# Kernel optimization log

Measured on AMD Instinct MI355X. Metric: run time of the kernel, lower is better.

Reference implementation:

```python
"""One inference step of a one-layer hybrid decoder (parallel retention + short gated convolution head groups, memory cross-attention, SwiGLU FFN), applied to a prompt group and a sample group that share the same weights.

Inputs:
  x_prompt    (BATCH, SEQ, D_MODEL)        new sequences, positions 0..SEQ-1
  x_sample    (DEC_BATCH, DEC_SEQ, D_MODEL) new tokens, positions PAST_LEN..PAST_LEN+DEC_SEQ-1
  mem_prompt  (BATCH, N_MEM, D_MODEL)      memory tokens of the prompt requests
  state_ret   (DEPTH, DEC_BATCH, RET_HEADS, RET_DIM, RET_DIM)  retention state after PAST_LEN tokens
  state_conv  (DEPTH, DEC_BATCH, CONV_K-1, CONV_WIDTH)        last 2 conv-input rows
  cache_mem_k (DEPTH, DEC_BATCH, N_MEM, XA_HEADS, XA_DIM)     memory keys of the sample requests
  cache_mem_v (DEPTH, DEC_BATCH, N_MEM, XA_HEADS, XA_DIM)     memory values of the sample requests
  weights (leading DEPTH axis except final_g)

Output tuple:
  (y_prompt        (BATCH, SEQ, D_MODEL),
   y_sample        (DEC_BATCH, DEC_SEQ, D_MODEL),
   state_ret_prompt  (DEPTH, BATCH, RET_HEADS, RET_DIM, RET_DIM),
   state_ret_sample  (DEPTH, DEC_BATCH, RET_HEADS, RET_DIM, RET_DIM),
   state_conv_prompt (DEPTH, BATCH, CONV_K-1, CONV_WIDTH),
   state_conv_sample (DEPTH, DEC_BATCH, CONV_K-1, CONV_WIDTH),
   cache_mem_k_prompt (DEPTH, BATCH, N_MEM, XA_HEADS, XA_DIM),
   cache_mem_v_prompt (DEPTH, BATCH, N_MEM, XA_HEADS, XA_DIM))
"""
import jax, jax.numpy as jnp
from jax import lax

D_MODEL = 2048
BATCH = 4
SEQ = 2048
DEPTH = 1
DEC_BATCH = 128
DEC_SEQ = 8
PAST_LEN = 16384

MIX_WIDTH = D_MODEL
RET_WIDTH = MIX_WIDTH // 2
CONV_WIDTH = MIX_WIDTH - RET_WIDTH
RET_HEADS = 8
RET_DIM = RET_WIDTH // RET_HEADS
RET_CHUNK = 128
CONV_K = 3
ROPE_BASE = 10000.0
N_MEM = 256
XA_HEADS = 4
XA_DIM = D_MODEL // XA_HEADS
D_FF = -(-8 * D_MODEL // (3 * 256)) * 256
IN_COLS = 4 * RET_WIDTH + 3 * CONV_WIDTH
RMS_EPS = 1e-6
GN_EPS = 1e-5


def rmsnorm(x, g):
    xf = x.astype(jnp.float32)
    y = xf * lax.rsqrt(jnp.mean(xf * xf, axis=-1, keepdims=True) + RMS_EPS)
    return (y * g.astype(jnp.float32)).astype(x.dtype)


def rotary(x, pos):
    half = x.shape[-1] // 2
    inv = ROPE_BASE ** (-jnp.arange(half, dtype=jnp.float32) / half)
    ang = pos.astype(jnp.float32)[:, None] * inv[None, :]
    cos = jnp.cos(ang)[None, :, None, :]
    sin = jnp.sin(ang)[None, :, None, :]
    x1, x2 = x[..., :half], x[..., half:]
    return jnp.concatenate([x1 * cos - x2 * sin, x1 * sin + x2 * cos], axis=-1)


def retention(q, k, v, s0):
    """Chunkwise-recurrent multi-scale retention, exact w.r.t. the per-token recurrence
    S_n = gamma S_{n-1} + k_n^T v_n, o_n = q_n S_n.
    q, k, v: (B, T, H, D) float32; s0: (B, H, D, D) float32."""
    B, T, H, D = q.shape
    L = RET_CHUNK if T % RET_CHUNK == 0 else T
    n = T // L
    lg = jnp.log(1.0 - 2.0 ** (-5.0 - jnp.arange(H, dtype=jnp.float32)))
    idx = jnp.arange(L, dtype=jnp.float32)
    rel = idx[:, None] - idx[None, :]
    dmask = jnp.exp(jnp.where(rel[None] >= 0, rel[None] * lg[:, None, None], -jnp.inf))
    q_dec = jnp.exp((idx + 1.0)[:, None] * lg[None, :])
    k_dec = jnp.exp((L - 1.0 - idx)[:, None] * lg[None, :])
    chunk_dec = jnp.exp(L * lg)

    def to_chunks(t):
        return jnp.moveaxis(t.reshape(B, n, L, H, D), 1, 0)

    def step(s, inp):
        qc, kc, vc = inp
        scores = jnp.einsum('blhd,bmhd->bhlm', qc, kc) * dmask[None]
        inner = jnp.einsum('bhlm,bmhd->blhd', scores, vc)
        cross = jnp.einsum('blhd,bhde->blhe', qc, s) * q_dec[None, :, :, None]
        s_new = s * chunk_dec[None, :, None, None] + jnp.einsum(
            'blhd,blhe->bhde', kc * k_dec[None, :, :, None], vc)
        return s_new, inner + cross

    s_fin, out = lax.scan(step, s0, (to_chunks(q), to_chunks(k), to_chunks(v)))
    out = jnp.moveaxis(out, 0, 1).reshape(B, T, H, D)
    return out, s_fin


def mixer_sublayer(x, pos, s0, conv_buf, ln_g, w_in, conv_w, gn_g, w_out):
    """Pre-norm parallel head groups: retention (RET_WIDTH) || short gated conv (CONV_WIDTH)."""
    B, T, _ = x.shape
    h = rmsnorm(x, ln_g)
    z = h @ w_in
    R, C = RET_WIDTH, CONV_WIDTH
    q, k, v, g, bg, cg, hin = jnp.split(
        z, [R, 2 * R, 3 * R, 4 * R, 4 * R + C, 4 * R + 2 * C], axis=-1)
    q = rotary(q.astype(jnp.float32).reshape(B, T, RET_HEADS, RET_DIM), pos)
    k = rotary(k.astype(jnp.float32).reshape(B, T, RET_HEADS, RET_DIM), pos) * (RET_DIM ** -0.5)
    v = v.astype(jnp.float32).reshape(B, T, RET_HEADS, RET_DIM)
    o, s_new = retention(q, k, v, s0.astype(jnp.float32))
    mu = jnp.mean(o, axis=-1, keepdims=True)
    var = jnp.mean(jnp.square(o - mu), axis=-1, keepdims=True)
    on = ((o - mu) * lax.rsqrt(var + GN_EPS)).reshape(B, T, R) * gn_g.astype(jnp.float32)
    ret_out = (jax.nn.silu(g.astype(jnp.float32)) * on).astype(x.dtype)
    u = cg * hin
    u_pad = jnp.concatenate([conv_buf.astype(u.dtype), u], axis=1)
    conv = (conv_w[0] * u_pad[:, :T] + conv_w[1] * u_pad[:, 1:T + 1]
            + conv_w[2] * u_pad[:, 2:T + 2])
    conv_out = bg * conv
    new_buf = u_pad[:, -(CONV_K - 1):]
    mix = jnp.concatenate([ret_out, conv_out], axis=-1) @ w_out
    return x + mix, s_new, new_buf


def memory_kv(mem, ln_mem_g, w_mk, w_mv):
    B, N, _ = mem.shape
    hm = rmsnorm(mem, ln_mem_g)
    mk = (hm @ w_mk).reshape(B, N, XA_HEADS, XA_DIM)
    mv = (hm @ w_mv).reshape(B, N, XA_HEADS, XA_DIM)
    return mk, mv


def memory_xattn_sublayer(x, ln_g, w_xq, w_xo, mk, mv):
    B, T, _ = x.shape
    h = rmsnorm(x, ln_g)
    q = (h @ w_xq).reshape(B, T, XA_HEADS, XA_DIM).astype(jnp.float32)
    s = jnp.einsum('bthd,bnhd->bhtn', q, mk.astype(jnp.float32)) * (XA_DIM ** -0.5)
    p = jax.nn.softmax(s, axis=-1)
    o = jnp.einsum('bhtn,bnhd->bthd', p, mv.astype(jnp.float32)).reshape(B, T, D_MODEL)
    return x + o.astype(x.dtype) @ w_xo


def ffn_sublayer(x, ln_g, w_gate, w_up, w_down):
    h = rmsnorm(x, ln_g)
    return x + (jax.nn.silu(h @ w_gate) * (h @ w_up)) @ w_down


def setup_inputs(seed: int = 0) -> dict:
    key = jax.random.key(seed)
    ks = jax.random.split(key, 24)
    f32 = jnp.float32

    def nrm(k, shape, scale=1.0):
        return jax.random.normal(k, shape, f32) * scale

    def gain(k, shape):
        return 1.0 + 0.05 * jax.random.normal(k, shape, f32)

    return {
        "x_prompt": nrm(ks[0], (BATCH, SEQ, D_MODEL)),
        "x_sample": nrm(ks[1], (DEC_BATCH, DEC_SEQ, D_MODEL)),
        "mem_prompt": nrm(ks[2], (BATCH, N_MEM, D_MODEL)),
        "state_ret": nrm(ks[3], (DEPTH, DEC_BATCH, RET_HEADS, RET_DIM, RET_DIM)),
        "state_conv": nrm(ks[4], (DEPTH, DEC_BATCH, CONV_K - 1, CONV_WIDTH)),
        "cache_mem_k": nrm(ks[5], (DEPTH, DEC_BATCH, N_MEM, XA_HEADS, XA_DIM)),
        "cache_mem_v": nrm(ks[6], (DEPTH, DEC_BATCH, N_MEM, XA_HEADS, XA_DIM)),
        "ln_mix_g": gain(ks[7], (DEPTH, D_MODEL)),
        "w_in": nrm(ks[8], (DEPTH, D_MODEL, IN_COLS), D_MODEL ** -0.5),
        "conv_w": nrm(ks[9], (DEPTH, CONV_K, CONV_WIDTH), CONV_K ** -0.5),
        "ret_gn_g": gain(ks[10], (DEPTH, RET_WIDTH)),
        "w_mix_out": nrm(ks[11], (DEPTH, MIX_WIDTH, D_MODEL), MIX_WIDTH ** -0.5),
        "ln_mem_g": gain(ks[12], (DEPTH, D_MODEL)),
        "ln_xa_g": gain(ks[13], (DEPTH, D_MODEL)),
        "w_xq": nrm(ks[14], (DEPTH, D_MODEL, D_MODEL), D_MODEL ** -0.5),
        "w_mk": nrm(ks[15], (DEPTH, D_MODEL, D_MODEL), D_MODEL ** -0.5),
        "w_mv": nrm(ks[16], (DEPTH, D_MODEL, D_MODEL), D_MODEL ** -0.5),
        "w_xo": nrm(ks[17], (DEPTH, D_MODEL, D_MODEL), D_MODEL ** -0.5),
        "ln_ffn_g": gain(ks[18], (DEPTH, D_MODEL)),
        "w_gate": nrm(ks[19], (DEPTH, D_MODEL, D_FF), D_MODEL ** -0.5),
        "w_up": nrm(ks[20], (DEPTH, D_MODEL, D_FF), D_MODEL ** -0.5),
        "w_down": nrm(ks[21], (DEPTH, D_FF, D_MODEL), D_FF ** -0.5),
        "final_g": gain(ks[22], (D_MODEL,)),
    }


def reference(x_prompt, x_sample, mem_prompt, state_ret, state_conv, cache_mem_k, cache_mem_v,
              ln_mix_g, w_in, conv_w, ret_gn_g, w_mix_out, ln_mem_g, ln_xa_g, w_xq, w_mk, w_mv,
              w_xo, ln_ffn_g, w_gate, w_up, w_down, final_g):
    Bp, Tp, _ = x_prompt.shape
    Bs, Ts, _ = x_sample.shape
    pos_p = jnp.arange(Tp, dtype=jnp.int32)
    pos_s = PAST_LEN + jnp.arange(Ts, dtype=jnp.int32)
    yp, ys = x_prompt, x_sample
    ret_p, ret_s, conv_p, conv_s, mk_p_all, mv_p_all = [], [], [], [], [], []
    for l in range(DEPTH):
        s0_p = jnp.zeros((Bp, RET_HEADS, RET_DIM, RET_DIM), jnp.float32)
        buf0_p = jnp.zeros((Bp, CONV_K - 1, CONV_WIDTH), x_prompt.dtype)
        yp, sp, cp = mixer_sublayer(yp, pos_p, s0_p, buf0_p, ln_mix_g[l], w_in[l], conv_w[l],
                                    ret_gn_g[l], w_mix_out[l])
        ys, ss, cs = mixer_sublayer(ys, pos_s, state_ret[l], state_conv[l], ln_mix_g[l], w_in[l],
                                    conv_w[l], ret_gn_g[l], w_mix_out[l])
        mk_p, mv_p = memory_kv(mem_prompt, ln_mem_g[l], w_mk[l], w_mv[l])
        yp = memory_xattn_sublayer(yp, ln_xa_g[l], w_xq[l], w_xo[l], mk_p, mv_p)
        ys = memory_xattn_sublayer(ys, ln_xa_g[l], w_xq[l], w_xo[l], cache_mem_k[l], cache_mem_v[l])
        yp = ffn_sublayer(yp, ln_ffn_g[l], w_gate[l], w_up[l], w_down[l])
        ys = ffn_sublayer(ys, ln_ffn_g[l], w_gate[l], w_up[l], w_down[l])
        ret_p.append(sp)
        ret_s.append(ss)
        conv_p.append(cp)
        conv_s.append(cs)
        mk_p_all.append(mk_p)
        mv_p_all.append(mv_p)
    y_prompt = rmsnorm(yp, final_g)
    y_sample = rmsnorm(ys, final_g)
    state_ret_prompt = jnp.stack(ret_p)
    state_ret_sample = jnp.stack(ret_s)
    state_conv_prompt = jnp.stack(conv_p)
    state_conv_sample = jnp.stack(conv_s)
    cache_mem_k_prompt = jnp.stack(mk_p_all)
    cache_mem_v_prompt = jnp.stack(mv_p_all)
    return (y_prompt, y_sample, state_ret_prompt, state_ret_sample, state_conv_prompt,
            state_conv_sample, cache_mem_k_prompt, cache_mem_v_prompt)
```

## Files before the change

### kernel.hip

```cpp
#include <hip/hip_runtime.h>
#include <hip/hip_cooperative_groups.h>
#include <cstdio>
#include <cstdint>
namespace cg = cooperative_groups;

#define LAS __attribute__((address_space(3)))
typedef unsigned short bf16_t;
typedef short bf16x8 __attribute__((ext_vector_type(8)));
typedef float f32x4 __attribute__((ext_vector_type(4)));
typedef float f32x2 __attribute__((ext_vector_type(2)));
typedef unsigned u32x4 __attribute__((ext_vector_type(4)));
typedef unsigned u32x2 __attribute__((ext_vector_type(2)));

constexpr int DM = 2048, TP = 2048, BP = 4, MP = BP * TP, BS = 128, TS = 8, MS = BS * TS, MT = MP + MS;
constexpr int INC = 7168, RH = 8, RD = 128, NMEM = 256, XH = 4, XD = 512, DFF = 5632, PAST = 16384;
constexpr int ZQ = 0, ZK = 1024, ZV = 2048, ZG = 3072, ZBG = 4096, ZCG = 5120, ZHIN = 6144;
constexpr float RMS_EPS = 1e-6f, GN_EPS = 1e-5f;
constexpr float QSCALE = 0.04419417382415922f * 1.4426950408889634f;
constexpr float KSCALE = 0.08838834764831845f;
constexpr size_t O_Y = 0, O_SRP = (size_t)MT * DM, O_SRS = O_SRP + (size_t)BP * RH * RD * RD, O_SCP = O_SRS + (size_t)BS * RH * RD * RD,
                 O_SCS = O_SCP + (size_t)BP * 2 * 1024, O_MK = O_SCS + (size_t)BS * 2 * 1024, O_MV = O_MK + (size_t)BP * NMEM * DM;
constexpr size_t MiB = 1u << 20;
constexpr size_t WS_CTL = 0, WS_ROPE = 1 * MiB, WS_WIN = 4 * MiB, WS_WMO = WS_WIN + 28 * MiB, WS_WXQ = WS_WMO + 8 * MiB, WS_WXO = WS_WXQ + 8 * MiB,
                 WS_WMKV = WS_WXO + 8 * MiB, WS_WGU = WS_WMKV + 16 * MiB, WS_WD = WS_WGU + 44 * MiB, WS_H1 = WS_WD + 22 * MiB, WS_HM = WS_H1 + 36 * MiB,
                 WS_Z = WS_HM + 4 * MiB, WS_MIX = WS_Z + 126 * MiB, WS_X = WS_MIX + 36 * MiB, WS_X1B = WS_X + 72 * MiB, WS_Q = WS_X1B + 36 * MiB,
                 WS_P = WS_Q + 36 * MiB, WS_AO = WS_P + 16 * MiB, WS_X2B = WS_AO + 36 * MiB, WS_HFF = WS_X2B + 36 * MiB, WS_KV = WS_HFF + 99 * MiB,
                 WS_MKB = WS_KV + 32 * MiB, WS_VT = WS_MKB + 4 * MiB, WS_END = WS_VT + 4 * MiB;
constexpr int CW_SSQ1 = 0, CW_SSQ2 = 16384, CW_SSQ3 = 32768, CW_ATT = 49152, CW_N = 49152 + 64, CW_BAR = 65536;
constexpr size_t CTL_ZERO_BYTES = 512 * 1024;
constexpr int LDS_BYTES = 147456;
constexpr int NTHR = 512;

__device__ __forceinline__ unsigned f2bf(float f) { unsigned u = __builtin_bit_cast(unsigned, f); return (u + 0x7fffu + ((u >> 16) & 1u)) >> 16; }
__device__ __forceinline__ float bf2f(unsigned short h) { return __builtin_bit_cast(float, (unsigned)h << 16); }
typedef __bf16 bf16x2_t __attribute__((ext_vector_type(2)));
__device__ __forceinline__ unsigned pk2(float lo, float hi) { const f32x2 v = {lo, hi}; const bf16x2_t b = __builtin_convertvector(v, bf16x2_t); return __builtin_bit_cast(unsigned, b); }
__device__ __forceinline__ float bflo(unsigned w) { return __builtin_bit_cast(float, w << 16); }
__device__ __forceinline__ float bfhi(unsigned w) { return __builtin_bit_cast(float, w & 0xffff0000u); }
__device__ __forceinline__ float wave_sum(float v) {
#pragma unroll
    for (int o = 1; o < 64; o <<= 1) v += __shfl_xor(v, o);
    return v;
}
__device__ __forceinline__ float wave_max(float v) {
#pragma unroll
    for (int o = 1; o < 64; o <<= 1) v = fmaxf(v, __shfl_xor(v, o));
    return v;
}
__device__ __forceinline__ float silu_f(float x) { return x * __builtin_amdgcn_rcpf(1.0f + __builtin_amdgcn_exp2f(-1.4426950408889634f * x)); }
#define LDS_WAIT() asm volatile("s_waitcnt lgkmcnt(0)" ::: "memory")

namespace pg8 {
constexpr int BM = 256, BK = 64, HALF = 128, HTB = HALF * BK * 2, STAGE_BYTES = 8 * HTB, NXCD = 8, WGM = 8;
__host__ __device__ __forceinline__ int lds_byte(int r, int c) { const int st = (r >> 4) * 2 + (c >> 5), rr = r & 15, cc = c & 31, ob = rr * 64 + cc * 2; return st * 1024 + (ob ^ (((ob >> 9) & 1) << 5)); }
__host__ __device__ __forceinline__ void stage_rc(int b, int& R, int& C) { const int st = b / 1024, sb = b % 1024, swz = sb ^ (((sb >> 9) & 1) << 5); R = (st >> 1) * 16 + swz / 64; C = (st & 1) * 32 + (swz % 64) / 2; }
__host__ __device__ __forceinline__ int perm32(int rho) { const int n = rho >> 4, i = rho & 15; return 8 * (i >> 2) + 4 * n + (i & 3); }

struct Unit { int pm, pn; };
struct Gemm { const bf16_t* A; const bf16_t* Bt; int lda, ldb, K; };

struct StaticOrder {
    int nM, nN, nwg, G, c;
    __device__ void init(int M, int N, int G_, int c_) { nM = M / BM; nN = N / BM; nwg = nM * nN; G = G_; c = c_; }
    __device__ bool next(int i, Unit& u) const {
        const long L = (long)i * G + c; if (L >= nwg) return false;
        int wgid = (int)L; { const int q = nwg / NXCD, r = nwg % NXCD, xcd = wgid % NXCD, off = wgid / NXCD; wgid = (xcd < r ? xcd * (q + 1) : r * (q + 1) + (xcd - r) * q) + off; }
        const int nig = WGM * nN, gid = wgid / nig, fm = gid * WGM, gsz = (nM - fm) < WGM ? (nM - fm) : WGM;
        u.pm = fm + ((wgid % nig) % gsz); u.pn = (wgid % nig) / gsz; return true;
    }
};
struct ListOrder {
    int pm, pn0, n;
    __device__ bool next(int i, Unit& u) const { if (i >= n) return false; u.pm = pm; u.pn = pn0 + i; return true; }
};

template <class Epi, class Sched, bool ALIGN_EPI>
__device__ __forceinline__ void gemm_phase(LAS unsigned char* lds, const Gemm g, const Sched& S, const Epi& E) {
    const int tid = threadIdx.x, wid = __builtin_amdgcn_readfirstlane(tid >> 6), lane = tid & 63, wr = wid >> 2, wc = wid & 3, fr = lane & 15, fq = lane >> 4;
    int Kop = g.K; asm volatile("" : "+s"(Kop));
    const int K = Kop, nt = K / BK;
    unsigned voffA[2], voffB[2];
#pragma unroll
    for (int i = 0; i < 2; ++i) { int R, C; stage_rc(tid * 16 + i * 8192, R, C); const int Rb = Epi::PERM ? ((R & ~31) + perm32(R & 31)) : R;
        voffA[i] = (unsigned)(R * g.lda + C) * 2u; voffB[i] = (unsigned)(Rb * g.ldb + C) * 2u; }
    const size_t kstep = (size_t)(BK * 2);
    const size_t hstepA = (size_t)HALF * g.lda * 2, hstepB = (size_t)HALF * g.ldb * 2;
    const size_t tstepA = 2 * hstepA, tstepB = 2 * hstepB;
    const unsigned ldsw = (unsigned)wid * 1024u;
    const int aoff = lds_byte(wr * 64 + fr, fq * 8), boff = lds_byte(wc * 32 + fr, fq * 8);
#define PG8_SA(b, h) (((b) * 2 + (h)) * HTB)
#define PG8_SB(b, h) ((4 + (b) * 2 + (h)) * HTB)
#define PG8_STAGE(bufoff, gbase, voff) do { _Pragma("unroll") for (int _i = 0; _i < 2; ++_i) \
        __builtin_amdgcn_global_load_lds((const unsigned*)((const char*)(gbase) + (voff)[_i]), (LAS unsigned*)(lds + (bufoff) + ldsw + _i * 8192), 16, 0, 0); } while (0)
#define PG8_LDA(dst, b, h) do { _Pragma("unroll") for (int m = 0; m < 4; ++m) _Pragma("unroll") for (int k = 0; k < 2; ++k) dst[m][k] = *(const LAS bf16x8*)(lds + PG8_SA(b, h) + aoff + m * 2048 + k * 1024); } while (0)
#define PG8_LDB(dst, b, h) do { _Pragma("unroll") for (int n = 0; n < 2; ++n) _Pragma("unroll") for (int k = 0; k < 2; ++k) dst[n][k] = *(const LAS bf16x8*)(lds + PG8_SB(b, h) + boff + n * 2048 + k * 1024); } while (0)
#define PG8_MMA(ai, bj, At, Bt) do { __builtin_amdgcn_s_setprio(1); _Pragma("unroll") for (int m = 0; m < 4; ++m) _Pragma("unroll") for (int n = 0; n < 2; ++n) _Pragma("unroll") for (int k = 0; k < 2; ++k) \
        acc[ai][bj][m][n] = __builtin_amdgcn_mfma_f32_16x16x32_bf16(Bt[n][k], At[m][k], acc[ai][bj][m][n], 0, 0, 0); __builtin_amdgcn_s_setprio(0); } while (0)
#define PG8_WAIT_V(n) asm volatile("s_waitcnt vmcnt(" #n ")" ::: "memory")
#define PG8_WAIT_L(n) asm volatile("s_waitcnt lgkmcnt(" #n ")" ::: "memory")
#define PG8_BAR __builtin_amdgcn_s_barrier()
#define PG8_SCHED __builtin_amdgcn_sched_barrier(0)
    Unit cur, nxt; int ui = 0;
    if (!S.next(0, cur)) return;
    f32x4 acc[2][2][4][2];
#pragma unroll
    for (int a = 0; a < 2; ++a)
#pragma unroll
        for (int b = 0; b < 2; ++b)
#pragma unroll
            for (int m = 0; m < 4; ++m)
#pragma unroll
                for (int n = 0; n < 2; ++n) acc[a][b][m][n] = (f32x4){0.f, 0.f, 0.f, 0.f};
    bf16x8 At[4][2], B0[2][2], B1[2][2];
    const char* cA = (const char*)g.A + (size_t)cur.pm * tstepA; const char* cB = (const char*)g.Bt + (size_t)cur.pn * tstepB;
    PG8_STAGE(PG8_SB(0, 0), cB, voffB); PG8_STAGE(PG8_SB(0, 1), cB + hstepB, voffB); PG8_STAGE(PG8_SA(0, 0), cA, voffA); PG8_STAGE(PG8_SA(0, 1), cA + hstepA, voffA);
    if (wr == 1) PG8_BAR;
    PG8_WAIT_V(2); PG8_BAR;
    PG8_STAGE(PG8_SB(1, 0), cB + kstep, voffB); PG8_STAGE(PG8_SA(1, 0), cA + kstep, voffA); PG8_STAGE(PG8_SB(1, 1), cB + hstepB + kstep, voffB);
    PG8_WAIT_V(6); PG8_BAR;
    for (;;) {
        const bool has_next = S.next(ui + 1, nxt);
        const char* nA = has_next ? (const char*)g.A + (size_t)nxt.pm * tstepA : cA; const char* nB = has_next ? (const char*)g.Bt + (size_t)nxt.pn * tstepB : cB;
        for (int t = 0; t < nt; t += 2) {
            const bool last = (t == nt - 2);
            const char* a1 = cA + (size_t)(t + 1) * kstep;
            const char* a2 = last ? nA : cA + (size_t)(t + 2) * kstep; const char* b2 = last ? nB : cB + (size_t)(t + 2) * kstep;
            const char* a3 = a2 + kstep; const char* b3 = b2 + kstep;
            PG8_LDB(B0, 0, 0); PG8_LDB(B1, 0, 1); PG8_SCHED; PG8_LDA(At, 0, 0); PG8_STAGE(PG8_SA(1, 1), a1 + hstepA, voffA);
            PG8_WAIT_V(8); PG8_WAIT_L(0); PG8_BAR; PG8_MMA(0, 0, At, B0); PG8_MMA(0, 1, At, B1); PG8_BAR; PG8_SCHED;
            PG8_LDA(At, 0, 1); PG8_STAGE(PG8_SB(0, 0), b2, voffB); PG8_STAGE(PG8_SB(0, 1), b2 + hstepB, voffB); PG8_STAGE(PG8_SA(0, 0), a2, voffA);
            PG8_WAIT_V(8); PG8_WAIT_L(0); PG8_BAR; PG8_MMA(1, 0, At, B0); PG8_MMA(1, 1, At, B1); PG8_BAR; PG8_SCHED;
            PG8_LDB(B0, 1, 0); PG8_LDB(B1, 1, 1); PG8_SCHED; PG8_LDA(At, 1, 0); PG8_STAGE(PG8_SA(0, 1), a2 + hstepA, voffA);
            PG8_WAIT_V(8); PG8_WAIT_L(0); PG8_BAR; PG8_MMA(0, 0, At, B0); PG8_MMA(0, 1, At, B1); PG8_BAR; PG8_SCHED;
            PG8_LDA(At, 1, 1); PG8_STAGE(PG8_SB(1, 0), b3, voffB); PG8_STAGE(PG8_SB(1, 1), b3 + hstepB, voffB); PG8_STAGE(PG8_SA(1, 0), a3, voffA);
            PG8_WAIT_V(8); PG8_WAIT_L(0); PG8_BAR; PG8_MMA(1, 0, At, B0); PG8_MMA(1, 1, At, B1); PG8_BAR; PG8_SCHED;
        }
        if constexpr (ALIGN_EPI) { if (wr == 0) PG8_BAR; }
        if constexpr (!Epi::AFTER_DRAIN) { E(acc, cur, wr, wc, fr, fq); }
        if (!has_next) break;
#pragma unroll
        for (int a = 0; a < 2; ++a)
#pragma unroll
            for (int b = 0; b < 2; ++b)
#pragma unroll
                for (int m = 0; m < 4; ++m)
#pragma unroll
                    for (int n = 0; n < 2; ++n) acc[a][b][m][n] = (f32x4){0.f, 0.f, 0.f, 0.f};
        cur = nxt; cA = nA; cB = nB; ++ui;
        if constexpr (ALIGN_EPI) { if (wr == 1) PG8_BAR; }
    }
    PG8_WAIT_V(0);
    if constexpr (!ALIGN_EPI) { if (wr == 0) PG8_BAR; }
    PG8_BAR;
    if constexpr (Epi::AFTER_DRAIN) { E.fused(acc, cur, wr, wc, fr, fq, lds, wid, lane); }
#undef PG8_SA
#undef PG8_SB
#undef PG8_STAGE
#undef PG8_LDA
#undef PG8_LDB
#undef PG8_MMA
#undef PG8_WAIT_V
#undef PG8_WAIT_L
#undef PG8_BAR
#undef PG8_SCHED
}

typedef f32x4 Acc[2][2][4][2];

struct EpiBf16 {
    static constexpr bool PERM = true, AFTER_DRAIN = false;
    bf16_t* O; int ldc; const float* ssq; float mul;
    __device__ __forceinline__ void operator()(const Acc& acc, const Unit& u, int wr, int wc, int fr, int fq) const {
        const int row0 = u.pm * BM + wr * 64 + fr, col0 = u.pn * BM + wc * 32 + 8 * fq;
#pragma unroll
        for (int ai = 0; ai < 2; ++ai)
#pragma unroll
            for (int m = 0; m < 4; ++m) { const int row = row0 + ai * HALF + m * 16; bf16_t* rowp = O + (size_t)row * ldc + col0;
                float sc = mul; if (ssq) sc *= rsqrtf(ssq[row] * (1.0f / DM) + RMS_EPS);
#pragma unroll
                for (int bj = 0; bj < 2; ++bj) { const f32x4 v0 = acc[ai][bj][m][0] * sc, v1 = acc[ai][bj][m][1] * sc;
                    u32x4 w; w.x = pk2(v0[0], v0[1]); w.y = pk2(v0[2], v0[3]); w.z = pk2(v1[0], v1[1]); w.w = pk2(v1[2], v1[3]);
                    *(u32x4*)(rowp + bj * HALF) = w; } }
    }
};
struct EpiSwiglu {
    static constexpr bool PERM = true, AFTER_DRAIN = false;
    bf16_t* O; const float* ssq;
    __device__ __forceinline__ void operator()(const Acc& acc, const Unit& u, int wr, int wc, int fr, int fq) const {
        const int row0 = u.pm * BM + wr * 64 + fr, col0 = u.pn * HALF + wc * 32 + 8 * fq;
#pragma unroll
        for (int ai = 0; ai < 2; ++ai)
#pragma unroll
            for (int m = 0; m < 4; ++m) { const int row = row0 + ai * HALF + m * 16;
                const float rs = rsqrtf(ssq[row] * (1.0f / DM) + RMS_EPS);
                float h[8];
#pragma unroll
                for (int n = 0; n < 2; ++n)
#pragma unroll
                    for (int e = 0; e < 4; ++e) { const float gg = acc[ai][0][m][n][e] * rs, uu = acc[ai][1][m][n][e] * rs; h[n * 4 + e] = silu_f(gg) * uu; }
                u32x4 w; w.x = pk2(h[0], h[1]); w.y = pk2(h[2], h[3]); w.z = pk2(h[4], h[5]); w.w = pk2(h[6], h[7]);
                *(u32x4*)(O + (size_t)row * DFF + col0) = w; }
    }
};
struct EpiRes {
    static constexpr bool PERM = false, AFTER_DRAIN = false;
    const float* res_p; const float* res_s;
    float* out; bf16_t* xb; float* ssq;
    __device__ __forceinline__ void operator()(const Acc& acc, const Unit& u, int wr, int wc, int fr, int fq) const {
        const int col0 = u.pn * BM + wc * 32 + 4 * fq;
        const float* rbase = (u.pm * BM < MP) ? res_p : (res_s - (size_t)MP * DM);
#pragma unroll
        for (int ai = 0; ai < 2; ++ai)
#pragma unroll
            for (int m = 0; m < 4; ++m) { const int row = u.pm * BM + ai * HALF + wr * 64 + m * 16 + fr; const size_t off = (size_t)row * DM + col0; float ss = 0.f;
#pragma unroll
                for (int bj = 0; bj < 2; ++bj)
#pragma unroll
                    for (int n = 0; n < 2; ++n) { const size_t o2 = off + bj * HALF + n * 16; const f32x4 bs = *(const f32x4*)(rbase + o2); const f32x4 o = bs + acc[ai][bj][m][n];
                        ss += (o[0] * o[0] + o[1] * o[1]) + (o[2] * o[2] + o[3] * o[3]);
                        *(f32x4*)(out + o2) = o;
                        if (xb) { u32x2 w; w.x = pk2(o[0], o[1]); w.y = pk2(o[2], o[3]); *(u32x2*)(xb + o2) = w; } }
                ss += __shfl_xor(ss, 16); ss += __shfl_xor(ss, 32);
                if (fq == 0) unsafeAtomicAdd(ssq + row, ss);
                asm volatile("" ::: "memory"); }
    }
};
struct EpiMemKV {
    static constexpr bool PERM = false, AFTER_DRAIN = false;
    float* outk; float* outv; bf16_t* mkb; bf16_t* vt;
    __device__ __forceinline__ void operator()(const Acc& acc, const Unit& u, int wr, int wc, int fr, int fq) const {
        const int col0 = u.pn * BM + wc * 32 + 4 * fq; const bool isv = col0 >= DM;
#pragma unroll
        for (int ai = 0; ai < 2; ++ai)
#pragma unroll
            for (int m = 0; m < 4; ++m) { const int row = u.pm * BM + ai * HALF + wr * 64 + m * 16 + fr;
#pragma unroll
                for (int bj = 0; bj < 2; ++bj)
#pragma unroll
                    for (int n = 0; n < 2; ++n) { const int c = col0 + bj * HALF + n * 16; const f32x4 o = acc[ai][bj][m][n];
                        if (!isv) { *(f32x4*)(outk + (size_t)row * DM + c) = o; u32x2 w; w.x = pk2(o[0], o[1]); w.y = pk2(o[2], o[3]); *(u32x2*)(mkb + (size_t)row * DM + c) = w; }
                        else { const int cv = c - DM; *(f32x4*)(outv + (size_t)row * DM + cv) = o; const int b = row >> 8, key = row & 255, h = cv >> 9, d = cv & 511;
                            bf16_t* p = vt + ((size_t)((b * XH + h) * XD + d)) * NMEM + key;
                            p[0] = (bf16_t)f2bf(o[0]); p[NMEM] = (bf16_t)f2bf(o[1]); p[2 * NMEM] = (bf16_t)f2bf(o[2]); p[3 * NMEM] = (bf16_t)f2bf(o[3]); } } }
    }
};
struct EpiSoftmax {
    static constexpr bool PERM = true, AFTER_DRAIN = true;
    bf16_t* P; int h;
    __device__ __forceinline__ void fused(Acc& acc, const Unit& u, int wr, int wc, int fr, int fq, LAS unsigned char* lds, int wid, int lane) const {
        LAS float* red = (LAS float*)lds; LAS float* red2 = red + 1024;
#pragma unroll
        for (int ai = 0; ai < 2; ++ai)
#pragma unroll
            for (int m = 0; m < 4; ++m) { float v = -3.0e38f;
#pragma unroll
                for (int bj = 0; bj < 2; ++bj)
#pragma unroll
                    for (int n = 0; n < 2; ++n) { const f32x4 x = acc[ai][bj][m][n]; v = fmaxf(v, fmaxf(fmaxf(x[0], x[1]), fmaxf(x[2], x[3]))); }
                v = fmaxf(v, __shfl_xor(v, 16)); v = fmaxf(v, __shfl_xor(v, 32));
                if (fq == 0) red[(ai * HALF + wr * 64 + m * 16 + fr) * 4 + wc] = v; }
        LDS_WAIT(); __builtin_amdgcn_s_barrier(); asm volatile("" ::: "memory");
#pragma unroll
        for (int ai = 0; ai < 2; ++ai)
#pragma unroll
            for (int m = 0; m < 4; ++m) { const int r = ai * HALF + wr * 64 + m * 16 + fr; const f32x4 t = *(const LAS f32x4*)(red + r * 4);
                const float mx = fmaxf(fmaxf(t[0], t[1]), fmaxf(t[2], t[3])); float s = 0.f;
#pragma unroll
                for (int bj = 0; bj < 2; ++bj)
#pragma unroll
                    for (int n = 0; n < 2; ++n) { f32x4 x = acc[ai][bj][m][n];
#pragma unroll
                        for (int e = 0; e < 4; ++e) { x[e] = __builtin_amdgcn_exp2f(x[e] - mx); s += x[e]; }
                        acc[ai][bj][m][n] = x; }
                s += __shfl_xor(s, 16); s += __shfl_xor(s, 32);
                if (fq == 0) red2[r * 4 + wc] = s; }
        LDS_WAIT(); __builtin_amdgcn_s_barrier(); asm volatile("" ::: "memory");
        const int b = u.pm >> 3, rb = u.pm & 7;
#pragma unroll
        for (int ai = 0; ai < 2; ++ai)
#pragma unroll
            for (int m = 0; m < 4; ++m) { const int r = ai * HALF + wr * 64 + m * 16 + fr; const f32x4 t = *(const LAS f32x4*)(red2 + r * 4);
                const float inv = 1.0f / ((t[0] + t[1]) + (t[2] + t[3]));
                bf16_t* rowp = P + ((size_t)((b * XH + h) * TP + rb * BM + r)) * NMEM + wc * 32 + 8 * fq;
#pragma unroll
                for (int bj = 0; bj < 2; ++bj) { const f32x4 v0 = acc[ai][bj][m][0] * inv, v1 = acc[ai][bj][m][1] * inv;
                    u32x4 w; w.x = pk2(v0[0], v0[1]); w.y = pk2(v0[2], v0[3]); w.z = pk2(v1[0], v1[1]); w.w = pk2(v1[2], v1[3]);
                    *(u32x4*)(rowp + bj * HALF) = w; } }
        LDS_WAIT(); __builtin_amdgcn_s_barrier(); asm volatile("" ::: "memory");
    }
};
struct EpiPV {
    static constexpr bool PERM = true, AFTER_DRAIN = false;
    bf16_t* AO;
    __device__ __forceinline__ void operator()(const Acc& acc, const Unit& u, int wr, int wc, int fr, int fq) const {
        const int bh = u.pm >> 3, rb = u.pm & 7, b = bh >> 2, h = bh & 3, ct = u.pn & 1;
        const int row0 = b * TP + rb * BM + wr * 64 + fr, col0 = h * XD + ct * BM + wc * 32 + 8 * fq;
#pragma unroll
        for (int ai = 0; ai < 2; ++ai)
#pragma unroll
            for (int m = 0; m < 4; ++m) { bf16_t* rowp = AO + (size_t)(row0 + ai * HALF + m * 16) * DM + col0;
#pragma unroll
                for (int bj = 0; bj < 2; ++bj) { const f32x4 v0 = acc[ai][bj][m][0], v1 = acc[ai][bj][m][1];
                    u32x4 w; w.x = pk2(v0[0], v0[1]); w.y = pk2(v0[2], v0[3]); w.z = pk2(v1[0], v1[1]); w.w = pk2(v1[2], v1[3]);
                    *(u32x4*)(rowp + bj * HALF) = w; } }
    }
};
}

struct Args { const float* in[23]; float* out; unsigned char* ws; int lo, hi, coop, pad; };

__device__ __forceinline__ void transpose_item(const float* W, int K, int N, bf16_t* WT, int drow, const float* gain, int k0, int n0, int lane) {
    const float* src = W + (size_t)k0 * N + n0 + lane;
    float v[64];
#pragma unroll
    for (int i = 0; i < 64; ++i) v[i] = src[(size_t)i * N];
    if (gain) {
#pragma unroll
        for (int i = 0; i < 64; ++i) v[i] *= gain[k0 + i];
    }
    bf16_t* dst = WT + (size_t)drow * K + k0;
#pragma unroll
    for (int c = 0; c < 8; ++c) { u32x4 o; o.x = pk2(v[8 * c], v[8 * c + 1]); o.y = pk2(v[8 * c + 2], v[8 * c + 3]); o.z = pk2(v[8 * c + 4], v[8 * c + 5]); o.w = pk2(v[8 * c + 6], v[8 * c + 7]);
        *(u32x4*)(dst + 8 * c) = o; }
}
__device__ __forceinline__ void rms_row_bf16(const float* x, const float* g, bf16_t* o, int lane) {
    const f32x4* xr = (const f32x4*)x + lane; f32x4 v[8]; float s = 0.f;
#pragma unroll
    for (int j = 0; j < 8; ++j) { v[j] = xr[64 * j]; s += (v[j][0] * v[j][0] + v[j][1] * v[j][1]) + (v[j][2] * v[j][2] + v[j][3] * v[j][3]); }
    const float rstd = rsqrtf(wave_sum(s) * (1.0f / DM) + RMS_EPS);
    const f32x4* gr = (const f32x4*)g + lane; u32x2* o8 = (u32x2*)o + lane;
#pragma unroll
    for (int j = 0; j < 8; ++j) { const f32x4 gg = gr[64 * j]; u32x2 w; w.x = pk2(v[j][0] * rstd * gg[0], v[j][1] * rstd * gg[1]); w.y = pk2(v[j][2] * rstd * gg[2], v[j][3] * rstd * gg[3]); o8[64 * j] = w; }
}
__device__ __forceinline__ void p0_prologue(const Args& a, LAS unsigned char* lds) {
    const int tid = threadIdx.x, lane = tid & 63, wave = tid >> 6, G = gridDim.x;
    unsigned char* ws = a.ws;
    { unsigned* ctl = (unsigned*)(ws + WS_CTL); for (int i = blockIdx.x * NTHR + tid; i < CW_N; i += G * NTHR) ctl[i] = 0u; }
    { float* rc = (float*)(ws + WS_ROPE); float* rs = rc + 2056 * 64;
      for (int i = blockIdx.x * NTHR + tid; i < 2056 * 64; i += G * NTHR) { const int idx = i >> 6, f = i & 63; const int pos = idx < 2048 ? idx : PAST + idx - 2048;
          const float inv = exp2f(-(float)f * (13.287712379549449f / 64.0f)); const float ang = (float)pos * inv;
          const double ad = (double)ang; const double k = __builtin_rint(ad * 0.15915494309189535); const float r = (float)(ad - k * 6.283185307179586);
          rc[i] = cosf(r); rs[i] = sinf(r); } }
    const int gw = blockIdx.x * 8 + wave, NGW = G * 8;
    constexpr int I_IN = 32 * 112, I_SQ = 32 * 32, I_FF = 32 * 88, I_DN = 88 * 32;
    constexpr int NITEMS = I_IN + 5 * I_SQ + 2 * I_FF + I_DN;
    for (int it = gw; it < NITEMS; it += NGW) {
        int r = it;
        if (r < I_IN) { const int kb = r / 112, nb = r % 112; transpose_item(a.in[8], DM, INC, (bf16_t*)(ws + WS_WIN), nb * 64 + lane, nullptr, kb * 64, nb * 64, lane); continue; } r -= I_IN;
        if (r < 5 * I_SQ) { const int w = r / I_SQ, q = r % I_SQ, kb = q / 32, nb = q % 32;
            const float* src; bf16_t* dst; const float* gain = nullptr; int roff = 0;
            if (w == 0) { src = a.in[11]; dst = (bf16_t*)(ws + WS_WMO); }
            else if (w == 1) { src = a.in[14]; dst = (bf16_t*)(ws + WS_WXQ); gain = a.in[13]; }
            else if (w == 2) { src = a.in[15]; dst = (bf16_t*)(ws + WS_WMKV); }
            else if (w == 3) { src = a.in[16]; dst = (bf16_t*)(ws + WS_WMKV); roff = DM; }
            else { src = a.in[17]; dst = (bf16_t*)(ws + WS_WXO); }
            transpose_item(src, DM, DM, dst, roff + nb * 64 + lane, gain, kb * 64, nb * 64, lane); continue; } r -= 5 * I_SQ;
        if (r < 2 * I_FF) { const int w = r / I_FF, q = r % I_FF, kb = q / 88, nb = q % 88, n = nb * 64 + lane;
            transpose_item(w == 0 ? a.in[19] : a.in[20], DM, DFF, (bf16_t*)(ws + WS_WGU), (n >> 7) * 256 + w * 128 + (n & 127), a.in[18], kb * 64, nb * 64, lane); continue; } r -= 2 * I_FF;
        { const int kb = r / 32, nb = r % 32; transpose_item(a.in[21], DFF, DM, (bf16_t*)(ws + WS_WD), nb * 64 + lane, nullptr, kb * 64, nb * 64, lane); }
    }
    for (int m = gw; m < MT + BP * NMEM; m += NGW) {
        if (m < MP) rms_row_bf16(a.in[0] + (size_t)m * DM, a.in[7], (bf16_t*)(ws + WS_H1) + (size_t)m * DM, lane);
        else if (m < MT) rms_row_bf16(a.in[1] + (size_t)(m - MP) * DM, a.in[7], (bf16_t*)(ws + WS_H1) + (size_t)m * DM, lane);
        else rms_row_bf16(a.in[2] + (size_t)(m - MT) * DM, a.in[12], (bf16_t*)(ws + WS_HM) + (size_t)(m - MT) * DM, lane);
    }
}

constexpr int RP = 136;
constexpr int RTILE = 128 * RP * 2;
__device__ __forceinline__ bf16x8 rfrag(const LAS unsigned char* tile, int row, int ks, int fq) { return *(const LAS bf16x8*)(tile + (row * RP + 32 * ks + 8 * fq) * 2); }
__device__ __forceinline__ float ret_lg2(int h) { return log2f(1.0f - exp2f(-5.0f - (float)h)); }

template <bool TRANSPOSE> __device__ __forceinline__ void stage_rot(const bf16_t* Z, int r0, int coff, int posidx0, const float* ropeC, const float* ropeS, LAS unsigned char* dst, float scale, float lg2, bool decay) {
    const int tid = threadIdx.x, j = tid >> 2, dq = tid & 3;
    const bf16_t* src = Z + (size_t)(r0 + j) * INC + coff + 16 * dq;
    const u32x4 a0 = *(const u32x4*)(src), a1 = *(const u32x4*)(src + 8), b0 = *(const u32x4*)(src + 64), b1 = *(const u32x4*)(src + 72);
    const float* cs = ropeC + (size_t)(posidx0 + j) * 64 + 16 * dq; const float* sn = ropeS + (size_t)(posidx0 + j) * 64 + 16 * dq;
    float sc = scale; if (decay) sc *= exp2f((float)(127 - j) * lg2);
    float y1[16], y2[16];
#pragma unroll
    for (int e = 0; e < 16; ++e) { const unsigned wa = (e < 8) ? a0[(e & 7) >> 1] : a1[(e & 7) >> 1]; const unsigned wb = (e < 8) ? b0[(e & 7) >> 1] : b1[(e & 7) >> 1];
        const float x1 = (e & 1) ? bfhi(wa) : bflo(wa), x2 = (e & 1) ? bfhi(wb) : bflo(wb); const float c = cs[e], s = sn[e];
        y1[e] = (x1 * c - x2 * s) * sc; y2[e] = (x1 * s + x2 * c) * sc; }
    if (TRANSPOSE) {
        LAS bf16_t* d = (LAS bf16_t*)dst;
#pragma unroll
        for (int e = 0; e < 16; ++e) { d[(16 * dq + e) * RP + j] = (bf16_t)f2bf(y1[e]); d[(64 + 16 * dq + e) * RP + j] = (bf16_t)f2bf(y2[e]); }
    } else {
        LAS unsigned char* p = dst + (j * RP + 16 * dq) * 2;
        u32x4 w;
        w.x = pk2(y1[0], y1[1]); w.y = pk2(y1[2], y1[3]); w.z = pk2(y1[4], y1[5]); w.w = pk2(y1[6], y1[7]); *(LAS u32x4*)(p) = w;
        w.x = pk2(y1[8], y1[9]); w.y = pk2(y1[10], y1[11]); w.z = pk2(y1[12], y1[13]); w.w = pk2(y1[14], y1[15]); *(LAS u32x4*)(p + 16) = w;
        w.x = pk2(y2[0], y2[1]); w.y = pk2(y2[2], y2[3]); w.z = pk2(y2[4], y2[5]); w.w = pk2(y2[6], y2[7]); *(LAS u32x4*)(p + 128) = w;
        w.x = pk2(y2[8], y2[9]); w.y = pk2(y2[10], y2[11]); w.z = pk2(y2[12], y2[13]); w.w = pk2(y2[14], y2[15]); *(LAS u32x4*)(p + 144) = w;
    }
}
__device__ __forceinline__ void stage_vt(const bf16_t* Z, int r0, int coff, LAS unsigned char* dst) {
    const int tid = threadIdx.x, j = tid >> 2, eq = tid & 3;
    const bf16_t* src = Z + (size_t)(r0 + j) * INC + coff + 32 * eq;
    LAS bf16_t* d = (LAS bf16_t*)dst;
#pragma unroll
    for (int q = 0; q < 4; ++q) { const u32x4 v = *(const u32x4*)(src + 8 * q);
#pragma unroll
        for (int e = 0; e < 8; ++e) { const unsigned w = v[e >> 1]; d[(32 * eq + 8 * q + e) * RP + j] = (bf16_t)((e & 1) ? (w >> 16) : (w & 0xffffu)); } }
}

__device__ __forceinline__ void r1_unit(const Args& a, LAS unsigned char* lds, int unit) {
    const int tid = threadIdx.x, lane = tid & 63, w = tid >> 6, fr = lane & 15, fq = lane >> 4;
    const int bh = unit >> 4, c = unit & 15, b = bh >> 3, h = bh & 7;
    const bf16_t* Z = (const bf16_t*)(a.ws + WS_Z); const float* ropeC = (const float*)(a.ws + WS_ROPE); const float* ropeS = ropeC + 2056 * 64;
    const int r0 = b * TP + c * 128; const float lg2 = ret_lg2(h);
    LAS unsigned char* KT = lds + RTILE; LAS unsigned char* VT = lds + 2 * RTILE;
    stage_rot<true>(Z, r0, ZK + h * RD, c * 128, ropeC, ropeS, KT, KSCALE, lg2, true);
    stage_vt(Z, r0, ZV + h * RD, VT);
    __syncthreads();
    f32x4 acc[8];
#pragma unroll
    for (int t = 0; t < 8; ++t) acc[t] = (f32x4){0.f, 0.f, 0.f, 0.f};
#pragma unroll
    for (int ks = 0; ks < 4; ++ks) { const bf16x8 y = rfrag(VT, 16 * w + fr, ks, fq);
#pragma unroll
        for (int t = 0; t < 8; ++t) { const bf16x8 x = rfrag(KT, 16 * t + fr, ks, fq); acc[t] = __builtin_amdgcn_mfma_f32_16x16x32_bf16(x, y, acc[t], 0, 0, 0); } }
    float* kv = (float*)(a.ws + WS_KV) + ((size_t)unit * 128 + 16 * w + fr) * 128 + 4 * fq;
#pragma unroll
    for (int t = 0; t < 8; ++t) *(f32x4*)(kv + 16 * t) = acc[t];
    __syncthreads();
}

__device__ __forceinline__ void r2_unit(const Args& a, LAS unsigned char* lds, int bh, int c) {
    const int tid = threadIdx.x, lane = tid & 63, w = tid >> 6, fr = lane & 15, fq = lane >> 4;
    const int b = bh >> 3, h = bh & 7;
    const bf16_t* Z = (const bf16_t*)(a.ws + WS_Z); const float* ropeC = (const float*)(a.ws + WS_ROPE); const float* ropeS = ropeC + 2056 * 64;
    const int r0 = b * TP + c * 128; const float lg2 = ret_lg2(h);
    LAS unsigned char* QL = lds; LAS unsigned char* KL = lds + RTILE; LAS unsigned char* VT = lds + 2 * RTILE; LAS unsigned char* ST = lds + 3 * RTILE;
    stage_rot<false>(Z, r0, ZQ + h * RD, c * 128, ropeC, ropeS, QL, 1.0f, lg2, false);
    stage_rot<false>(Z, r0, ZK + h * RD, c * 128, ropeC, ropeS, KL, KSCALE, lg2, false);
    stage_vt(Z, r0, ZV + h * RD, VT);
    {
        const float cd = exp2f(128.0f * lg2);
        f32x4 s[8];
#pragma unroll
        for (int k = 0; k < 8; ++k) s[k] = (f32x4){0.f, 0.f, 0.f, 0.f};
        const float* kv = (const float*)(a.ws + WS_KV) + (size_t)(bh * 16) * 16384 + tid * 4;
        const float cd2 = cd * cd;
        int j = 0;
        for (; j + 2 <= c; j += 2) { f32x4 v0[8], v1[8];
#pragma unroll
            for (int k = 0; k < 8; ++k) { const float* p = kv + (size_t)j * 16384 + k * 2048; v0[k] = *(const f32x4*)(p); v1[k] = *(const f32x4*)(p + 16384); }
#pragma unroll
            for (int k = 0; k < 8; ++k) s[k] = s[k] * cd2 + (v0[k] * cd + v1[k]); }
        for (; j < c; ++j) {
#pragma unroll
            for (int k = 0; k < 8; ++k) { const f32x4 v = *(const f32x4*)(kv + (size_t)j * 16384 + k * 2048); s[k] = s[k] * cd + v; } }
#pragma unroll
        for (int k = 0; k < 8; ++k) { const int idx = tid + 512 * k, e = idx >> 5, d4 = (idx & 31) * 4; u32x2 wv; wv.x = pk2(s[k][0], s[k][1]); wv.y = pk2(s[k][2], s[k][3]);
            *(LAS u32x2*)(ST + (e * RP + d4) * 2) = wv; }
        if (c == 15) {
            float* so = a.out + O_SRP + (size_t)bh * 16384;
#pragma unroll
            for (int k = 0; k < 8; ++k) { const f32x4 v = *(const f32x4*)(kv + (size_t)15 * 16384 + k * 2048); const f32x4 f = s[k] * cd + v;
                const int idx = tid + 512 * k, e = idx >> 5, d4 = (idx & 31) * 4;
                so[(d4 + 0) * 128 + e] = f[0]; so[(d4 + 1) * 128 + e] = f[1]; so[(d4 + 2) * 128 + e] = f[2]; so[(d4 + 3) * 128 + e] = f[3]; }
        }
    }
    __syncthreads();
    const int il = 16 * w + fr;
    bf16x8 yq[4];
#pragma unroll
    for (int ks = 0; ks < 4; ++ks) yq[ks] = rfrag(QL, il, ks, fq);
    f32x4 o[8], sc[8];
#pragma unroll
    for (int t = 0; t < 8; ++t) { o[t] = (f32x4){0.f, 0.f, 0.f, 0.f}; sc[t] = (f32x4){0.f, 0.f, 0.f, 0.f}; }
#pragma unroll
    for (int ks = 0; ks < 4; ++ks)
#pragma unroll
        for (int t = 0; t < 8; ++t) { const bf16x8 x = rfrag(ST, 16 * t + fr, ks, fq); o[t] = __builtin_amdgcn_mfma_f32_16x16x32_bf16(x, yq[ks], o[t], 0, 0, 0); }
    const float qd = exp2f((float)(il + 1) * lg2);
#pragma unroll
    for (int t = 0; t < 8; ++t) o[t] = o[t] * qd;
#pragma unroll
    for (int ks = 0; ks < 4; ++ks)
#pragma unroll
        for (int t = 0; t < 8; ++t) { const bf16x8 x = rfrag(KL, 16 * t + fr, ks, fq); sc[t] = __builtin_amdgcn_mfma_f32_16x16x32_bf16(x, yq[ks], sc[t], 0, 0, 0); }
    __syncthreads();
#pragma unroll
    for (int t = 0; t < 8; ++t) { float p[4];
#pragma unroll
        for (int r = 0; r < 4; ++r) { const int j = 16 * t + 4 * fq + r; p[r] = (j <= il) ? sc[t][r] * exp2f((float)(il - j) * lg2) : 0.f; }
        u32x2 wv; wv.x = pk2(p[0], p[1]); wv.y = pk2(p[2], p[3]); *(LAS u32x2*)(ST + (il * RP + 16 * t + 4 * fq) * 2) = wv; }
    LDS_WAIT();
#pragma unroll
    for (int ks = 0; ks < 4; ++ks) { const bf16x8 y = rfrag(ST, il, ks, fq);
#pragma unroll
        for (int t = 0; t < 8; ++t) { const bf16x8 x = rfrag(VT, 16 * t + fr, ks, fq); o[t] = __builtin_amdgcn_mfma_f32_16x16x32_bf16(x, y, o[t], 0, 0, 0); } }
    float s1 = 0.f;
#pragma unroll
    for (int t = 0; t < 8; ++t) s1 += (o[t][0] + o[t][1]) + (o[t][2] + o[t][3]);
    s1 += __shfl_xor(s1, 16); s1 += __shfl_xor(s1, 32);
    const float mu = s1 * (1.0f / 128.0f); float s2 = 0.f;
#pragma unroll
    for (int t = 0; t < 8; ++t) { o[t] = o[t] - mu; s2 += (o[t][0] * o[t][0] + o[t][1] * o[t][1]) + (o[t][2] * o[t][2] + o[t][3] * o[t][3]); }
    s2 += __shfl_xor(s2, 16); s2 += __shfl_xor(s2, 32);
    const float rstd = rsqrtf(s2 * (1.0f / 128.0f) + GN_EPS);
    const int row = r0 + il; const float* gn = a.in[10] + h * RD; const bf16_t* gz = Z + (size_t)row * INC + ZG + h * RD; bf16_t* mix = (bf16_t*)(a.ws + WS_MIX) + (size_t)row * DM + h * RD;
#pragma unroll
    for (int t = 0; t < 8; ++t) { const int e0 = 16 * t + 4 * fq; const f32x4 gg = *(const f32x4*)(gn + e0); const u32x2 gw = *(const u32x2*)(gz + e0);
        const float g0 = bflo(gw.x), g1 = bfhi(gw.x), g2 = bflo(gw.y), g3 = bfhi(gw.y);
        u32x2 wv; wv.x = pk2(silu_f(g0) * o[t][0] * rstd * gg[0], silu_f(g1) * o[t][1] * rstd * gg[1]); wv.y = pk2(silu_f(g2) * o[t][2] * rstd * gg[2], silu_f(g3) * o[t][3] * rstd * gg[3]);
        *(u32x2*)(mix + e0) = wv; }
    __syncthreads();
}

__device__ __forceinline__ void rs_unit(const Args& a, LAS unsigned char* lds, int unit) {
    const int tid = threadIdx.x, lane = tid & 63, w = tid >> 6;
    const int bs = unit >> 3, h = unit & 7; const float lg2 = ret_lg2(h);
    const bf16_t* Z = (const bf16_t*)(a.ws + WS_Z); const float* ropeC = (const float*)(a.ws + WS_ROPE); const float* ropeS = ropeC + 2056 * 64;
    const int r0 = MP + bs * TS;
    LAS float* qT = (LAS float*)lds;
    LAS float* kT = qT + 1024;
    LAS float* vL = kT + 1024;
    LAS float* scL = vL + 1024;
    LAS float* red = scL + 64;
    {
        const int which = tid >> 8, i = (tid >> 5) & 7, d = 2 * (tid & 31);
        const bf16_t* src = Z + (size_t)(r0 + i) * INC + (which ? ZK : ZQ) + h * RD + d;
        const unsigned wa = *(const unsigned*)src, wb = *(const unsigned*)(src + 64);
        const float* cs = ropeC + (size_t)(2048 + i) * 64 + d; const float* sn = ropeS + (size_t)(2048 + i) * 64 + d;
        const float sc = which ? KSCALE * exp2f((float)(7 - i) * lg2) : 1.0f;
        LAS float* dst = which ? kT : qT;
        { const float x1 = bflo(wa), x2 = bflo(wb), c = cs[0], s = sn[0]; dst[d * 8 + i] = (x1 * c - x2 * s) * sc; dst[(d + 64) * 8 + i] = (x1 * s + x2 * c) * sc; }
        { const float x1 = bfhi(wa), x2 = bfhi(wb), c = cs[1], s = sn[1]; dst[(d + 1) * 8 + i] = (x1 * c - x2 * s) * sc; dst[(d + 65) * 8 + i] = (x1 * s + x2 * c) * sc; }
        const int j = tid >> 6, e = 2 * (tid & 63); const unsigned wv = *(const unsigned*)(Z + (size_t)(r0 + j) * INC + ZV + h * RD + e);
        vL[j * 128 + e] = bflo(wv); vL[j * 128 + e + 1] = bfhi(wv);
    }
    __syncthreads();
    {
        const int pr = tid >> 3, i = pr >> 3, j = pr & 7, part = tid & 7; float s = 0.f;
#pragma unroll
        for (int d = 0; d < 16; ++d) s += qT[(part * 16 + d) * 8 + i] * kT[(part * 16 + d) * 8 + j];
        s += __shfl_xor(s, 1); s += __shfl_xor(s, 2); s += __shfl_xor(s, 4);
        if (part == 0) scL[i * 8 + j] = (j <= i) ? s * exp2f((float)(i - 7) * lg2) : 0.f;
    }
    {
        const int e = tid & 127, dg = tid >> 7; const float cd = exp2f(8.0f * lg2);
        float vr[8], cr[8];
#pragma unroll
        for (int j = 0; j < 8; ++j) { vr[j] = vL[j * 128 + e]; cr[j] = 0.f; }
        const float* s0 = a.in[3] + ((size_t)unit * 128 + dg * 32) * 128 + e; float* so = a.out + O_SRS + ((size_t)unit * 128 + dg * 32) * 128 + e;
        float sv[32];
#pragma unroll
        for (int d = 0; d < 32; ++d) sv[d] = s0[d * 128];
#pragma unroll
        for (int d = 0; d < 32; ++d) { const float s = sv[d]; const int dd = dg * 32 + d;
            const f32x4 q0 = *(const LAS f32x4*)(qT + dd * 8), q1 = *(const LAS f32x4*)(qT + dd * 8 + 4), k0 = *(const LAS f32x4*)(kT + dd * 8), k1 = *(const LAS f32x4*)(kT + dd * 8 + 4);
            float sn = s * cd;
#pragma unroll
            for (int i = 0; i < 4; ++i) { cr[i] += q0[i] * s; cr[i + 4] += q1[i] * s; sn += k0[i] * vr[i]; sn += k1[i] * vr[i + 4]; }
            so[d * 128] = sn; }
#pragma unroll
        for (int i = 0; i < 8; ++i) red[(dg * 8 + i) * 128 + e] = cr[i];
    }
    __syncthreads();
    {
        const int i = w; const float qd = exp2f((float)(i + 1) * lg2); float o[2];
#pragma unroll
        for (int q = 0; q < 2; ++q) { const int e = lane + 64 * q; float v = (red[(0 * 8 + i) * 128 + e] + red[(1 * 8 + i) * 128 + e]) + (red[(2 * 8 + i) * 128 + e] + red[(3 * 8 + i) * 128 + e]); v *= qd;
#pragma unroll
            for (int j = 0; j < 8; ++j) v += scL[i * 8 + j] * vL[j * 128 + e];
            o[q] = v; }
        const float mu = wave_sum(o[0] + o[1]) * (1.0f / 128.0f); o[0] -= mu; o[1] -= mu;
        const float rstd = rsqrtf(wave_sum(o[0] * o[0] + o[1] * o[1]) * (1.0f / 128.0f) + GN_EPS);
        const int row = r0 + i;
#pragma unroll
        for (int q = 0; q < 2; ++q) { const int e = lane + 64 * q; const float g = bf2f(Z[(size_t)row * INC + ZG + h * RD + e]);
            ((bf16_t*)(a.ws + WS_MIX))[(size_t)row * DM + h * RD + e] = (bf16_t)f2bf(silu_f(g) * o[q] * rstd * a.in[10][h * RD + e]); }
    }
    __syncthreads();
}

__device__ __forceinline__ void conv_block(const Args& a, int blk) {
    const int tid = threadIdx.x, grp = tid >> 7, c = (tid & 127) * 8;
    const int r0 = blk * 36 + grp * 9;
    const bf16_t* Z = (const bf16_t*)(a.ws + WS_Z);
    u32x4 cgv[11], hnv[11], bgv[9];
#pragma unroll
    for (int i = 0; i < 11; ++i) { const int row = r0 - 2 + i;
        if (row >= 0) { const bf16_t* zr = Z + (size_t)row * INC; cgv[i] = *(const u32x4*)(zr + ZCG + c); hnv[i] = *(const u32x4*)(zr + ZHIN + c); }
        else { cgv[i] = (u32x4){0u, 0u, 0u, 0u}; hnv[i] = cgv[i]; } }
#pragma unroll
    for (int i = 0; i < 9; ++i) bgv[i] = *(const u32x4*)(Z + (size_t)(r0 + i) * INC + ZBG + c);
    const float* cw = a.in[9] + c;
    float w0[8], w1[8], w2[8];
    { const f32x4 x0 = *(const f32x4*)(cw), x1 = *(const f32x4*)(cw + 4), y0 = *(const f32x4*)(cw + 1024), y1 = *(const f32x4*)(cw + 1028), z0 = *(const f32x4*)(cw + 2048), z1 = *(const f32x4*)(cw + 2052);
#pragma unroll
      for (int e = 0; e < 4; ++e) { w0[e] = x0[e]; w0[e + 4] = x1[e]; w1[e] = y0[e]; w1[e + 4] = y1[e]; w2[e] = z0[e]; w2[e + 4] = z1[e]; } }
#pragma unroll
    for (int i = 0; i < 9; ++i) { const int row = r0 + i;
        int t, T; const float* cbuf = nullptr; float* sout;
        if (row < MP) { t = row & (TP - 1); T = TP; sout = a.out + O_SCP + (size_t)(row >> 11) * 2048; }
        else { const int r = row - MP; t = r & 7; T = TS; cbuf = a.in[4] + (size_t)(r >> 3) * 2048; sout = a.out + O_SCS + (size_t)(r >> 3) * 2048; }
        float u2[8], u1[8], u0[8];
#pragma unroll
        for (int e = 0; e < 8; ++e) { const unsigned wc2 = cgv[i + 2][e >> 1], wh2 = hnv[i + 2][e >> 1], wc1 = cgv[i + 1][e >> 1], wh1 = hnv[i + 1][e >> 1], wc0 = cgv[i][e >> 1], wh0 = hnv[i][e >> 1];
            u2[e] = (e & 1) ? bfhi(wc2) * bfhi(wh2) : bflo(wc2) * bflo(wh2);
            u1[e] = (e & 1) ? bfhi(wc1) * bfhi(wh1) : bflo(wc1) * bflo(wh1);
            u0[e] = (e & 1) ? bfhi(wc0) * bfhi(wh0) : bflo(wc0) * bflo(wh0); }
        if (t < 2) {
            if (cbuf) { const f32x4 p0 = *(const f32x4*)(cbuf + t * 1024 + c), p1 = *(const f32x4*)(cbuf + t * 1024 + c + 4);
#pragma unroll
                for (int e = 0; e < 4; ++e) { u0[e] = p0[e]; u0[e + 4] = p1[e]; }
                if (t == 0) { const f32x4 q0 = *(const f32x4*)(cbuf + 1024 + c), q1 = *(const f32x4*)(cbuf + 1024 + c + 4);
#pragma unroll
                    for (int e = 0; e < 4; ++e) { u1[e] = q0[e]; u1[e + 4] = q1[e]; } } }
            else {
#pragma unroll
                for (int e = 0; e < 8; ++e) { u0[e] = 0.f; if (t == 0) u1[e] = 0.f; } } }
        float o[8];
#pragma unroll
        for (int e = 0; e < 8; ++e) { const unsigned wb = bgv[i][e >> 1]; const float bg = (e & 1) ? bfhi(wb) : bflo(wb); o[e] = bg * (w0[e] * u0[e] + w1[e] * u1[e] + w2[e] * u2[e]); }
        u32x4 ow; ow.x = pk2(o[0], o[1]); ow.y = pk2(o[2], o[3]); ow.z = pk2(o[4], o[5]); ow.w = pk2(o[6], o[7]);
        *(u32x4*)((bf16_t*)(a.ws + WS_MIX) + (size_t)row * DM + 1024 + c) = ow;
        if (t >= T - 2) { float* sp = sout + (t - (T - 2)) * 1024 + c; *(f32x4*)(sp) = (f32x4){u2[0], u2[1], u2[2], u2[3]}; *(f32x4*)(sp + 4) = (f32x4){u2[4], u2[5], u2[6], u2[7]}; } }
}

__device__ __forceinline__ void sa_unit(const Args& a, LAS unsigned char* lds, int unit) {
    const int tid = threadIdx.x, lane = tid & 63, w = tid >> 6;
    const int bs = unit >> 2, h = unit & 3;
    LAS float* SL = (LAS float*)lds;
    LAS float* PT = SL + 2048;
    LAS float* OR = PT + 2048;
    const bf16_t* Qb = (const bf16_t*)(a.ws + WS_Q) + (size_t)(MP + bs * TS) * DM + h * XD;
    float q[8][8];
#pragma unroll
    for (int r = 0; r < 8; ++r) { const u32x2 w0 = *(const u32x2*)(Qb + (size_t)r * DM + 4 * lane), w1 = *(const u32x2*)(Qb + (size_t)r * DM + 256 + 4 * lane);
        q[r][0] = bflo(w0.x); q[r][1] = bfhi(w0.x); q[r][2] = bflo(w0.y); q[r][3] = bfhi(w0.y); q[r][4] = bflo(w1.x); q[r][5] = bfhi(w1.x); q[r][6] = bflo(w1.y); q[r][7] = bfhi(w1.y); }
    const float* Kb = a.in[5] + ((size_t)(bs * NMEM) * XH + h) * XD;
    const int rsel = 4 * (lane & 1) + 2 * ((lane >> 1) & 1) + ((lane >> 2) & 1);
    for (int kk = 0; kk < 32; kk += 4) {
        f32x4 k0[4], k1[4];
#pragma unroll
        for (int u = 0; u < 4; ++u) { const float* p = Kb + (size_t)(32 * w + kk + u) * (XH * XD); k0[u] = *(const f32x4*)(p + 4 * lane); k1[u] = *(const f32x4*)(p + 256 + 4 * lane); }
#pragma unroll
        for (int u = 0; u < 4; ++u) { float p8[8];
#pragma unroll
            for (int r = 0; r < 8; ++r) p8[r] = (q[r][0] * k0[u][0] + q[r][1] * k0[u][1]) + (q[r][2] * k0[u][2] + q[r][3] * k0[u][3]) + (q[r][4] * k1[u][0] + q[r][5] * k1[u][1]) + (q[r][6] * k1[u][2] + q[r][7] * k1[u][3]);
            float q4[4], q2[2], q1;
#pragma unroll
            for (int i = 0; i < 4; ++i) { const float send = (lane & 1) ? p8[i] : p8[i + 4], keep = (lane & 1) ? p8[i + 4] : p8[i]; q4[i] = keep + __shfl_xor(send, 1); }
#pragma unroll
            for (int i = 0; i < 2; ++i) { const float send = (lane & 2) ? q4[i] : q4[i + 2], keep = (lane & 2) ? q4[i + 2] : q4[i]; q2[i] = keep + __shfl_xor(send, 2); }
            { const float send = (lane & 4) ? q2[0] : q2[1], keep = (lane & 4) ? q2[1] : q2[0]; q1 = keep + __shfl_xor(send, 4); }
            q1 += __shfl_xor(q1, 8); q1 += __shfl_xor(q1, 16); q1 += __shfl_xor(q1, 32);
            if (lane < 8) SL[rsel * 256 + 32 * w + kk + u] = q1; }
    }
    __syncthreads();
    {
        float v[4]; float mx = -3.0e38f;
#pragma unroll
        for (int i = 0; i < 4; ++i) { v[i] = SL[w * 256 + lane + 64 * i]; mx = fmaxf(mx, v[i]); }
        mx = wave_max(mx); float s = 0.f;
#pragma unroll
        for (int i = 0; i < 4; ++i) { v[i] = __builtin_amdgcn_exp2f(v[i] - mx); s += v[i]; }
        const float inv = 1.0f / wave_sum(s);
#pragma unroll
        for (int i = 0; i < 4; ++i) PT[(lane + 64 * i) * 8 + w] = v[i] * inv;
    }
    __syncthreads();
    {
        const int g = tid >> 7, c = tid & 127;
        const float* Vb = a.in[6] + ((size_t)(bs * NMEM + g * 64) * XH + h) * XD + 4 * c;
        f32x4 acc[8];
#pragma unroll
        for (int r = 0; r < 8; ++r) acc[r] = (f32x4){0.f, 0.f, 0.f, 0.f};
        for (int k8 = 0; k8 < 64; k8 += 8) { f32x4 v[8];
#pragma unroll
            for (int u = 0; u < 8; ++u) v[u] = *(const f32x4*)(Vb + (size_t)(k8 + u) * (XH * XD));
#pragma unroll
            for (int u = 0; u < 8; ++u) { const int key = g * 64 + k8 + u; const f32x4 p0 = *(const LAS f32x4*)(PT + key * 8), p1 = *(const LAS f32x4*)(PT + key * 8 + 4);
#pragma unroll
                for (int r = 0; r < 4; ++r) { acc[r] = acc[r] + v[u] * p0[r]; acc[r + 4] = acc[r + 4] + v[u] * p1[r]; } } }
#pragma unroll
        for (int r = 0; r < 8; ++r) *(LAS f32x4*)(OR + (g * 8 + r) * 512 + 4 * c) = acc[r];
    }
    __syncthreads();
    {
        f32x4 s0 = (f32x4){0.f, 0.f, 0.f, 0.f}, s1 = s0;
#pragma unroll
        for (int g = 0; g < 4; ++g) { s0 = s0 + *(const LAS f32x4*)(OR + (g * 8 + w) * 512 + 8 * lane); s1 = s1 + *(const LAS f32x4*)(OR + (g * 8 + w) * 512 + 8 * lane + 4); }
        u32x4 o; o.x = pk2(s0[0], s0[1]); o.y = pk2(s0[2], s0[3]); o.z = pk2(s1[0], s1[1]); o.w = pk2(s1[2], s1[3]);
        *(u32x4*)((bf16_t*)(a.ws + WS_AO) + (size_t)(MP + bs * TS + w) * DM + h * XD + 8 * lane) = o;
    }
    __syncthreads();
}


#define XB_TMO      128
#define XB_XCNT(j)  (256  + 64 * (j))
#define XB_XSUB(j)  (1280 + 64 * (j))
#define XB_XGEN(j)  (2304 + 64 * (j))
#define XB_TOP      3328
#define XB_TOPGEN   3392
#define XCD_BAR_WORDS 3456
#define XB_SPIN_CAP (1u << 18)
__device__ __forceinline__ unsigned xb_ld(unsigned* p)              { return __hip_atomic_load(p, __ATOMIC_RELAXED, __HIP_MEMORY_SCOPE_AGENT); }
__device__ __forceinline__ unsigned xb_add(unsigned* p, unsigned v) { return __hip_atomic_fetch_add(p, v, __ATOMIC_RELAXED, __HIP_MEMORY_SCOPE_AGENT); }
__device__ __forceinline__ unsigned xb_xcc_id() { return (unsigned)__builtin_amdgcn_s_getreg((3 << 11) | 20) & 0xFu; }
#define XB_SPIN(cond, bar) do { unsigned _sp = 0; while (cond) { __builtin_amdgcn_s_sleep(1); \
    if ((++_sp & 255u) == 0u) { if (xb_ld(&(bar)[XB_TMO])) break; if (_sp > XB_SPIN_CAP) { atomicAdd(&(bar)[XB_TMO], 1u); break; } } } } while (0)
struct XcdBarrier { unsigned* bar; unsigned x; volatile LAS unsigned* st; };
__device__ __forceinline__ XcdBarrier xcd_barrier_post(unsigned* bar, volatile LAS unsigned* st) {
    XcdBarrier b; b.bar = bar; b.x = xb_xcc_id(); b.st = st;
    if (threadIdx.x == 0) (void)xb_add(&bar[XB_XCNT(b.x)], 1u);
    return b;
}
__device__ __forceinline__ void xcd_barrier_complete(unsigned* bar, unsigned x, unsigned& nloc, unsigned& nx) {
    const unsigned G = gridDim.x * gridDim.y * gridDim.z;
    unsigned sum, cnt, mine, sp = 0u;
    for (;;) {
        sum = 0u; cnt = 0u; mine = 0u;
#pragma unroll
        for (unsigned j = 0; j < 16; ++j) { const unsigned c = xb_ld(&bar[XB_XCNT(j)]); sum += c; cnt += (c > 0u) ? 1u : 0u; mine = (j == x) ? c : mine; }
        if (sum == G) break;
        __builtin_amdgcn_s_sleep(1);
        if ((++sp & 255u) == 0u) { if (xb_ld(&bar[XB_TMO])) break; if (sp > XB_SPIN_CAP) { atomicAdd(&bar[XB_TMO], 1u); break; } }
    }
    nloc = mine > 0u ? mine : 1u; nx = cnt > 0u ? cnt : 1u;
}
__device__ __forceinline__ void xcd_barrier(const XcdBarrier& b) {
    asm volatile("s_waitcnt vmcnt(0)" ::: "memory");
    __syncthreads();
    if (threadIdx.x == 0) {
        unsigned* bar = b.bar;
        __builtin_amdgcn_s_waitcnt(0);
        unsigned nloc = b.st[0], nx = b.st[1];
        if (nloc == 0u) { xcd_barrier_complete(bar, b.x, nloc, nx); b.st[0] = nloc; b.st[1] = nx; }
        const unsigned old = xb_add(&bar[XB_XSUB(b.x)], 1u);
        const unsigned gen = old / nloc;
        if (old + 1u == (gen + 1u) * nloc) {
            __builtin_amdgcn_fence(__ATOMIC_RELEASE, "agent");
            asm volatile("s_waitcnt vmcnt(0)" ::: "memory");
            const unsigned og = xb_add(&bar[XB_TOP], 1u);
            const unsigned tg = og / nx;
            if (og + 1u == (tg + 1u) * nx) xb_add(&bar[XB_TOPGEN], 1u);
            else XB_SPIN(xb_ld(&bar[XB_TOPGEN]) == tg, bar);
            __builtin_amdgcn_fence(__ATOMIC_ACQUIRE, "agent");
            xb_add(&bar[XB_XGEN(b.x)], 1u);
            asm volatile("s_waitcnt vmcnt(0)" ::: "memory");
        } else {
            XB_SPIN(xb_ld(&bar[XB_XGEN(b.x)]) == gen, bar);
            __builtin_amdgcn_fence(__ATOMIC_ACQUIRE, "agent");
            asm volatile("s_waitcnt vmcnt(0)" ::: "memory");
        }
    }
    __syncthreads();
}

__global__ void __launch_bounds__(NTHR, 2) fwd_kernel(Args a) {
    extern __shared__ __attribute__((aligned(16))) unsigned char lds_raw[];
    LAS unsigned char* lds = (LAS unsigned char*)lds_raw;
    cg::grid_group grid = cg::this_grid();
    const int tid = threadIdx.x, lane = tid & 63, wave = tid >> 6, G = gridDim.x, bid = blockIdx.x;
    unsigned char* ws = a.ws;
    float* ctlf = (float*)(ws + WS_CTL);
    const int lo = a.lo, hi = a.hi;
    volatile LAS unsigned* xst = (volatile LAS unsigned*)(lds + LDS_BYTES - 64);
    if (tid < 2) xst[tid] = 0u;
    __syncthreads();
    XcdBarrier xbar; xbar.bar = (unsigned*)(ws + WS_CTL) + CW_BAR; xbar.x = 0; xbar.st = xst;
    if (a.coop) xbar = xcd_barrier_post((unsigned*)(ws + WS_CTL) + CW_BAR, xst);
#ifndef ONLY
#define ONLY -1
#endif
#define IN(k) ((ONLY < 0 || ONLY == (k)) && lo <= (k) && (k) < hi)
#ifndef PROBE_PHASE
#define PROBE_PHASE -1
#endif
#define REPS(k) ((PROBE_PHASE == (k)) ? 2 : 1)
#define RLOOP(k) for (int rep = 0; rep < REPS(k); ++rep)
#define RSYNC(k) do { if (rep + 1 < REPS(k)) xcd_barrier(xbar); } while (0)
#define SEAM(k) do { if (a.coop && IN(k) && IN((k) + 1)) { if ((k) == 0) grid.sync(); else xcd_barrier(xbar); } } while (0)

    if (IN(0)) RLOOP(0) { p0_prologue(a, lds); RSYNC(0); }
    SEAM(0);
    if (IN(1)) RLOOP(1) {
        { pg8::Gemm g{(const bf16_t*)(ws + WS_H1), (const bf16_t*)(ws + WS_WIN), DM, DM, DM}; pg8::StaticOrder S; S.init(MT, INC, G, bid);
          pg8::EpiBf16 E{(bf16_t*)(ws + WS_Z), INC, nullptr, 1.0f}; pg8::gemm_phase<pg8::EpiBf16, pg8::StaticOrder, true>(lds, g, S, E); }
        { pg8::Gemm g{(const bf16_t*)(ws + WS_HM), (const bf16_t*)(ws + WS_WMKV), DM, DM, DM}; pg8::StaticOrder S; S.init(BP * NMEM, 2 * DM, G, G - 1 - bid);
          pg8::EpiMemKV E{a.out + O_MK, a.out + O_MV, (bf16_t*)(ws + WS_MKB), (bf16_t*)(ws + WS_VT)}; pg8::gemm_phase<pg8::EpiMemKV, pg8::StaticOrder, true>(lds, g, S, E); }
        RSYNC(1);
    }
    SEAM(1);
    RLOOP(2) {
    if (IN(2)) {
        for (int u = bid; u < BP * RH * 16; u += G) r1_unit(a, lds, u);
        for (int u = bid; u < BS * RH; u += G) rs_unit(a, lds, u);
        for (int r = bid; r < MT / 36; r += G) conv_block(a, r);
    }
    SEAM(2);
    if (IN(3)) {
        for (int u = bid; u < BP * RH * 16; u += G) { const int v = u & 255, bh = v >> 3, c = (u < 256) ? (v & 7) : 15 - (v & 7); r2_unit(a, lds, bh, c); }
    }
    RSYNC(2);
    }
    SEAM(3);
    if (IN(4)) {
        pg8::Gemm g{(const bf16_t*)(ws + WS_MIX), (const bf16_t*)(ws + WS_WMO), DM, DM, DM}; pg8::StaticOrder S; S.init(MT, DM, G, bid);
        pg8::EpiRes E{a.in[0], a.in[1], (float*)(ws + WS_X), (bf16_t*)(ws + WS_X1B), ctlf + CW_SSQ1}; pg8::gemm_phase<pg8::EpiRes, pg8::StaticOrder, true>(lds, g, S, E);
    }
    SEAM(4);
    if (IN(5)) RLOOP(5) {
        pg8::Gemm g{(const bf16_t*)(ws + WS_X1B), (const bf16_t*)(ws + WS_WXQ), DM, DM, DM}; pg8::StaticOrder S; S.init(MT, DM, G, bid);
        pg8::EpiBf16 E{(bf16_t*)(ws + WS_Q), DM, ctlf + CW_SSQ1, QSCALE}; pg8::gemm_phase<pg8::EpiBf16, pg8::StaticOrder, true>(lds, g, S, E);
        RSYNC(5);
    }
    SEAM(5);
    if (IN(6)) {
#ifndef NO_PA
        if (bid < BP * XH * 8) { const int u = bid, bh = u >> 3, rb = u & 7, b = bh >> 2, h = bh & 3;
#ifndef NO_PA1
            { pg8::Gemm g{(const bf16_t*)(ws + WS_Q) + h * XD, (const bf16_t*)(ws + WS_MKB) + h * XD, DM, DM, XD}; pg8::ListOrder S{b * 8 + rb, b, 1};
              pg8::EpiSoftmax E{(bf16_t*)(ws + WS_P), h}; pg8::gemm_phase<pg8::EpiSoftmax, pg8::ListOrder, false>(lds, g, S, E); }
#endif
            __threadfence(); __syncthreads();
            { pg8::Gemm g{(const bf16_t*)(ws + WS_P), (const bf16_t*)(ws + WS_VT), NMEM, NMEM, NMEM}; pg8::ListOrder S{bh * 8 + rb, bh * 2, 2};
              pg8::EpiPV E{(bf16_t*)(ws + WS_AO)}; pg8::gemm_phase<pg8::EpiPV, pg8::ListOrder, true>(lds, g, S, E); }
            __syncthreads();
        }
#endif
#ifndef NO_SA
        LAS unsigned* nxt = (LAS unsigned*)(lds + 140000);
        RLOOP(6) for (;;) { __syncthreads(); if (tid == 0) *nxt = atomicAdd((unsigned*)(ws + WS_CTL) + CW_ATT + rep, 1u); __syncthreads(); const unsigned u = *nxt; if (u >= (unsigned)(BS * XH)) break; sa_unit(a, lds, (int)u); }
#endif
    }
    SEAM(6);
    if (IN(7)) {
        pg8::Gemm g{(const bf16_t*)(ws + WS_AO), (const bf16_t*)(ws + WS_WXO), DM, DM, DM}; pg8::StaticOrder S; S.init(MT, DM, G, bid);
        pg8::EpiRes E{(const float*)(ws + WS_X), (const float*)(ws + WS_X) + (size_t)MP * DM, (float*)(ws + WS_X), (bf16_t*)(ws + WS_X2B), ctlf + CW_SSQ2}; pg8::gemm_phase<pg8::EpiRes, pg8::StaticOrder, true>(lds, g, S, E);
    }
    SEAM(7);
    if (IN(8)) RLOOP(8) {
        pg8::Gemm g{(const bf16_t*)(ws + WS_X2B), (const bf16_t*)(ws + WS_WGU), DM, DM, DM}; pg8::StaticOrder S; S.init(MT, 2 * DFF, G, bid);
        pg8::EpiSwiglu E{(bf16_t*)(ws + WS_HFF), ctlf + CW_SSQ2}; pg8::gemm_phase<pg8::EpiSwiglu, pg8::StaticOrder, true>(lds, g, S, E);
        RSYNC(8);
    }
    SEAM(8);
    if (IN(9)) {
        pg8::Gemm g{(const bf16_t*)(ws + WS_HFF), (const bf16_t*)(ws + WS_WD), DFF, DFF, DFF}; pg8::StaticOrder S; S.init(MT, DM, G, bid);
        pg8::EpiRes E{(const float*)(ws + WS_X), (const float*)(ws + WS_X) + (size_t)MP * DM, a.out + O_Y, nullptr, ctlf + CW_SSQ3}; pg8::gemm_phase<pg8::EpiRes, pg8::StaticOrder, true>(lds, g, S, E);
    }
    SEAM(9);
    if (IN(10)) {
        const float* ssq = ctlf + CW_SSQ3; const float* fg = a.in[22];
        for (int m = bid * 8 + wave; m < MT; m += G * 8) { const float rstd = rsqrtf(ssq[m] * (1.0f / DM) + RMS_EPS); f32x4* y = (f32x4*)(a.out + O_Y + (size_t)m * DM) + lane;
#pragma unroll
            for (int j = 0; j < 8; ++j) { const f32x4 gg = ((const f32x4*)fg)[lane + 64 * j]; f32x4 v = y[64 * j]; v = v * rstd * gg; y[64 * j] = v; } }
    }
#undef IN
#undef SEAM
}

constexpr int NPHASE = 11;
#ifndef MK_COOP
#define MK_COOP 1
#endif
extern "C" void kernel_launch(void* const* d_in, const int* in_sizes, int n_in, void* d_out, int out_size, void* d_ws, size_t ws_size, hipStream_t stream) {
    static int grid = 0;
    if (grid == 0) {
        if (n_in != 23 || ws_size < WS_END) { fprintf(stderr, "kernel_launch: unexpected inputs (n_in %d, ws %zu < %zu)\n", n_in, ws_size, (size_t)WS_END); grid = -1; return; }
        int dev = 0, cus = 0, per_cu = 0;
        (void)hipGetDevice(&dev); (void)hipDeviceGetAttribute(&cus, hipDeviceAttributeMultiprocessorCount, dev);
        (void)hipFuncSetAttribute((const void*)fwd_kernel, hipFuncAttributeMaxDynamicSharedMemorySize, LDS_BYTES);
        (void)hipOccupancyMaxActiveBlocksPerMultiprocessor(&per_cu, (const void*)fwd_kernel, NTHR, LDS_BYTES);
        if (per_cu < 1) per_cu = 1;
        grid = cus * per_cu;
        if (grid < 128) { fprintf(stderr, "kernel_launch: grid %d < 128 workgroups: unsupported device\n", grid); grid = -1; return; }
        (void)hipGetLastError();
    }
    if (grid < 0) return;
    (void)hipMemsetAsync((char*)d_ws + WS_CTL, 0, CTL_ZERO_BYTES, stream);
    Args a{};
    for (int i = 0; i < 23; ++i) a.in[i] = (const float*)d_in[i];
    a.out = (float*)d_out; a.ws = (unsigned char*)d_ws;
#if MK_COOP
    a.lo = 0; a.hi = NPHASE; a.coop = 1;
    void* args[] = {&a};
    hipError_t e = hipLaunchCooperativeKernel((const void*)fwd_kernel, dim3(grid), dim3(NTHR), args, LDS_BYTES, stream);
    if (e != hipSuccess) fprintf(stderr, "cooperative launch failed: %s (grid %d)\n", hipGetErrorString(e), grid);
#else
    for (int p = 0; p < NPHASE; ++p) { a.lo = p; a.hi = p + 1; a.coop = 0; hipLaunchKernelGGL(fwd_kernel, dim3(grid), dim3(NTHR), LDS_BYTES, stream, a); }
#endif
}
```

Measured before the change: 1.875 ms.

## Split sample-token GEMMs into small tiled path and batch epilogue loads

The sample group (1024 rows) is split off the big 256x256-tile GEMMs for the mix-out, query, cross-attention output and down projections. It is handled by a new small 128x64-tile MFMA GEMM with its own residual and RMS-scaled epilogues. This cuts wasted tile work and rebalances the persistent grid. Several epilogues and norm loops are also restructured to issue all global loads before the arithmetic, and an opaque threadIdx helper is added to steer codegen. The small GEMM adds a separate, less pipelined path and extra per-block loops.

```diff
diff --git a/kernel.hip b/kernel.hip
--- a/kernel.hip
+++ b/kernel.hip
@@ -49,6 +49,7 @@
 }
 __device__ __forceinline__ float silu_f(float x) { return x * __builtin_amdgcn_rcpf(1.0f + __builtin_amdgcn_exp2f(-1.4426950408889634f * x)); }
 #define LDS_WAIT() asm volatile("s_waitcnt lgkmcnt(0)" ::: "memory")
+__device__ __forceinline__ int opaque_tid() { int t = threadIdx.x; asm volatile("" : "+v"(t)); return t; }
 
 namespace pg8 {
 constexpr int BM = 256, BK = 64, HALF = 128, HTB = HALF * BK * 2, STAGE_BYTES = 8 * HTB, NXCD = 8, WGM = 8;
@@ -76,7 +77,7 @@
 
 template <class Epi, class Sched, bool ALIGN_EPI>
 __device__ __forceinline__ void gemm_phase(LAS unsigned char* lds, const Gemm g, const Sched& S, const Epi& E) {
-    const int tid = threadIdx.x, wid = __builtin_amdgcn_readfirstlane(tid >> 6), lane = tid & 63, wr = wid >> 2, wc = wid & 3, fr = lane & 15, fq = lane >> 4;
+    const int tid = opaque_tid(), wid = __builtin_amdgcn_readfirstlane(tid >> 6), lane = tid & 63, wr = wid >> 2, wc = wid & 3, fr = lane & 15, fq = lane >> 4;
     int Kop = g.K; asm volatile("" : "+s"(Kop));
     const int K = Kop, nt = K / BK;
     unsigned voffA[2], voffB[2];
@@ -172,11 +173,16 @@
     bf16_t* O; int ldc; const float* ssq; float mul;
     __device__ __forceinline__ void operator()(const Acc& acc, const Unit& u, int wr, int wc, int fr, int fq) const {
         const int row0 = u.pm * BM + wr * 64 + fr, col0 = u.pn * BM + wc * 32 + 8 * fq;
+        float rsv[2][4];
 #pragma unroll
         for (int ai = 0; ai < 2; ++ai)
 #pragma unroll
+            for (int m = 0; m < 4; ++m) rsv[ai][m] = ssq ? ssq[row0 + ai * HALF + m * 16] : 0.f;
+#pragma unroll
+        for (int ai = 0; ai < 2; ++ai)
+#pragma unroll
             for (int m = 0; m < 4; ++m) { const int row = row0 + ai * HALF + m * 16; bf16_t* rowp = O + (size_t)row * ldc + col0;
-                float sc = mul; if (ssq) sc *= rsqrtf(ssq[row] * (1.0f / DM) + RMS_EPS);
+                float sc = mul; if (ssq) sc *= rsqrtf(rsv[ai][m] * (1.0f / DM) + RMS_EPS);
 #pragma unroll
                 for (int bj = 0; bj < 2; ++bj) { const f32x4 v0 = acc[ai][bj][m][0] * sc, v1 = acc[ai][bj][m][1] * sc;
                     u32x4 w; w.x = pk2(v0[0], v0[1]); w.y = pk2(v0[2], v0[3]); w.z = pk2(v1[0], v1[1]); w.w = pk2(v1[2], v1[3]);
@@ -188,11 +194,16 @@
     bf16_t* O; const float* ssq;
     __device__ __forceinline__ void operator()(const Acc& acc, const Unit& u, int wr, int wc, int fr, int fq) const {
         const int row0 = u.pm * BM + wr * 64 + fr, col0 = u.pn * HALF + wc * 32 + 8 * fq;
+        float rsv[2][4];
 #pragma unroll
         for (int ai = 0; ai < 2; ++ai)
 #pragma unroll
+            for (int m = 0; m < 4; ++m) rsv[ai][m] = ssq[row0 + ai * HALF + m * 16];
+#pragma unroll
+        for (int ai = 0; ai < 2; ++ai)
+#pragma unroll
             for (int m = 0; m < 4; ++m) { const int row = row0 + ai * HALF + m * 16;
-                const float rs = rsqrtf(ssq[row] * (1.0f / DM) + RMS_EPS);
+                const float rs = rsqrtf(rsv[ai][m] * (1.0f / DM) + RMS_EPS);
                 float h[8];
 #pragma unroll
                 for (int n = 0; n < 2; ++n)
@@ -212,16 +223,25 @@
 #pragma unroll
         for (int ai = 0; ai < 2; ++ai)
 #pragma unroll
-            for (int m = 0; m < 4; ++m) { const int row = u.pm * BM + ai * HALF + wr * 64 + m * 16 + fr; const size_t off = (size_t)row * DM + col0; float ss = 0.f;
-#pragma unroll
-                for (int bj = 0; bj < 2; ++bj)
-#pragma unroll
-                    for (int n = 0; n < 2; ++n) { const size_t o2 = off + bj * HALF + n * 16; const f32x4 bs = *(const f32x4*)(rbase + o2); const f32x4 o = bs + acc[ai][bj][m][n];
-                        ss += (o[0] * o[0] + o[1] * o[1]) + (o[2] * o[2] + o[3] * o[3]);
-                        *(f32x4*)(out + o2) = o;
-                        if (xb) { u32x2 w; w.x = pk2(o[0], o[1]); w.y = pk2(o[2], o[3]); *(u32x2*)(xb + o2) = w; } }
-                ss += __shfl_xor(ss, 16); ss += __shfl_xor(ss, 32);
-                if (fq == 0) unsafeAtomicAdd(ssq + row, ss);
+            for (int mp = 0; mp < 4; mp += 2) {
+                f32x4 bs[2][2][2];
+#pragma unroll
+                for (int mm = 0; mm < 2; ++mm) { const size_t off = (size_t)(u.pm * BM + ai * HALF + wr * 64 + (mp + mm) * 16 + fr) * DM + col0;
+#pragma unroll
+                    for (int bj = 0; bj < 2; ++bj)
+#pragma unroll
+                        for (int n = 0; n < 2; ++n) bs[mm][bj][n] = *(const f32x4*)(rbase + off + bj * HALF + n * 16); }
+#pragma unroll
+                for (int mm = 0; mm < 2; ++mm) { const int m = mp + mm; const int row = u.pm * BM + ai * HALF + wr * 64 + m * 16 + fr; const size_t off = (size_t)row * DM + col0; float ss = 0.f;
+#pragma unroll
+                    for (int bj = 0; bj < 2; ++bj)
+#pragma unroll
+                        for (int n = 0; n < 2; ++n) { const size_t o2 = off + bj * HALF + n * 16; const f32x4 o = bs[mm][bj][n] + acc[ai][bj][m][n];
+                            ss += (o[0] * o[0] + o[1] * o[1]) + (o[2] * o[2] + o[3] * o[3]);
+                            *(f32x4*)(out + o2) = o;
+                            if (xb) { u32x2 w; w.x = pk2(o[0], o[1]); w.y = pk2(o[2], o[3]); *(u32x2*)(xb + o2) = w; } }
+                    ss += __shfl_xor(ss, 16); ss += __shfl_xor(ss, 32);
+                    if (fq == 0) unsafeAtomicAdd(ssq + row, ss); }
                 asm volatile("" ::: "memory"); }
     }
 };
@@ -307,6 +327,58 @@
 };
 }
 
+
+struct SEpiRes {
+    const float* res; float* out; bf16_t* xb; float* ssq;
+    __device__ __forceinline__ void operator()(const f32x4 (&acc)[4], int row, int col0, int fq) const {
+        const size_t off = (size_t)row * DM + col0; f32x4 bs[4];
+#pragma unroll
+        for (int t = 0; t < 4; ++t) bs[t] = *(const f32x4*)(res + off + 16 * t);
+        float ss = 0.f;
+#pragma unroll
+        for (int t = 0; t < 4; ++t) { const f32x4 o = bs[t] + acc[t]; ss += (o[0] * o[0] + o[1] * o[1]) + (o[2] * o[2] + o[3] * o[3]);
+            *(f32x4*)(out + off + 16 * t) = o;
+            if (xb) { u32x2 w; w.x = pk2(o[0], o[1]); w.y = pk2(o[2], o[3]); *(u32x2*)(xb + off + 16 * t) = w; } }
+        ss += __shfl_xor(ss, 16); ss += __shfl_xor(ss, 32);
+        if (fq == 0) unsafeAtomicAdd(ssq + row, ss);
+    }
+};
+struct SEpiBf16 {
+    bf16_t* O; const float* ssq; float mul;
+    __device__ __forceinline__ void operator()(const f32x4 (&acc)[4], int row, int col0, int fq) const {
+        const float sc = mul * rsqrtf(ssq[row] * (1.0f / DM) + RMS_EPS);
+#pragma unroll
+        for (int t = 0; t < 4; ++t) { const f32x4 o = acc[t] * sc; u32x2 w; w.x = pk2(o[0], o[1]); w.y = pk2(o[2], o[3]); *(u32x2*)(O + (size_t)row * DM + col0 + 16 * t) = w; }
+    }
+};
+template <class SEpi>
+__device__ __forceinline__ void small_gemm(LAS unsigned char* lds, const bf16_t* A, int lda, const bf16_t* Bt, int ldb, int K, int tile, const SEpi& E) {
+    const int tid = opaque_tid(), lane = tid & 63, w = tid >> 6, fr = lane & 15, fq = lane >> 4;
+    const int tm = tile >> 5, tn = tile & 31, nt = K >> 6;
+    const bf16_t* Ap = A + (size_t)(tm * 128 + 16 * w + fr) * lda + 8 * fq;
+    const bf16_t* Bp = Bt + (size_t)(tn * 64 + (tid >> 3)) * ldb + (tid & 7) * 8;
+    const int wofs = (tid >> 3) * 144 + (tid & 7) * 16, rofs = fr * 144 + fq * 16;
+    f32x4 acc[4];
+#pragma unroll
+    for (int t = 0; t < 4; ++t) acc[t] = (f32x4){0.f, 0.f, 0.f, 0.f};
+    bf16x8 a0 = *(const bf16x8*)(Ap), a1 = *(const bf16x8*)(Ap + 32);
+    { const u32x4 b = *(const u32x4*)(Bp); *(LAS u32x4*)(lds + wofs) = b; }
+    __syncthreads();
+    for (int kt = 0; kt < nt; ++kt) {
+        const bool more = kt + 1 < nt;
+        u32x4 bn = (u32x4){0u, 0u, 0u, 0u}; bf16x8 an0 = a0, an1 = a1;
+        if (more) { bn = *(const u32x4*)(Bp + 64 * (kt + 1)); an0 = *(const bf16x8*)(Ap + 64 * (kt + 1)); an1 = *(const bf16x8*)(Ap + 64 * (kt + 1) + 32); }
+        const LAS unsigned char* bb = lds + (kt & 1) * 9216 + rofs;
+#pragma unroll
+        for (int t = 0; t < 4; ++t) { const bf16x8 x0 = *(const LAS bf16x8*)(bb + t * 16 * 144), x1 = *(const LAS bf16x8*)(bb + t * 16 * 144 + 64);
+            acc[t] = __builtin_amdgcn_mfma_f32_16x16x32_bf16(x0, a0, acc[t], 0, 0, 0); acc[t] = __builtin_amdgcn_mfma_f32_16x16x32_bf16(x1, a1, acc[t], 0, 0, 0); }
+        if (more) *(LAS u32x4*)(lds + ((kt + 1) & 1) * 9216 + wofs) = bn;
+        __syncthreads();
+        a0 = an0; a1 = an1;
+    }
+    E(acc, tm * 128 + 16 * w + fr, tn * 64 + 4 * fq, fq);
+}
+
 struct Args { const float* in[23]; float* out; unsigned char* ws; int lo, hi, coop, pad; };
 
 __device__ __forceinline__ void transpose_item(const float* W, int K, int N, bf16_t* WT, int drow, const float* gain, int k0, int n0, int lane) {
@@ -329,11 +401,14 @@
     for (int j = 0; j < 8; ++j) { v[j] = xr[64 * j]; s += (v[j][0] * v[j][0] + v[j][1] * v[j][1]) + (v[j][2] * v[j][2] + v[j][3] * v[j][3]); }
     const float rstd = rsqrtf(wave_sum(s) * (1.0f / DM) + RMS_EPS);
     const f32x4* gr = (const f32x4*)g + lane; u32x2* o8 = (u32x2*)o + lane;
-#pragma unroll
-    for (int j = 0; j < 8; ++j) { const f32x4 gg = gr[64 * j]; u32x2 w; w.x = pk2(v[j][0] * rstd * gg[0], v[j][1] * rstd * gg[1]); w.y = pk2(v[j][2] * rstd * gg[2], v[j][3] * rstd * gg[3]); o8[64 * j] = w; }
+    f32x4 ggv[8];
+#pragma unroll
+    for (int j = 0; j < 8; ++j) ggv[j] = gr[64 * j];
+#pragma unroll
+    for (int j = 0; j < 8; ++j) { const f32x4 gg = ggv[j]; u32x2 w; w.x = pk2(v[j][0] * rstd * gg[0], v[j][1] * rstd * gg[1]); w.y = pk2(v[j][2] * rstd * gg[2], v[j][3] * rstd * gg[3]); o8[64 * j] = w; }
 }
 __device__ __forceinline__ void p0_prologue(const Args& a, LAS unsigned char* lds) {
-    const int tid = threadIdx.x, lane = tid & 63, wave = tid >> 6, G = gridDim.x;
+    const int tid = opaque_tid(), lane = tid & 63, wave = tid >> 6, G = gridDim.x;
     unsigned char* ws = a.ws;
     { unsigned* ctl = (unsigned*)(ws + WS_CTL); for (int i = blockIdx.x * NTHR + tid; i < CW_N; i += G * NTHR) ctl[i] = 0u; }
     { float* rc = (float*)(ws + WS_ROPE); float* rs = rc + 2056 * 64;
@@ -372,7 +447,7 @@
 __device__ __forceinline__ float ret_lg2(int h) { return log2f(1.0f - exp2f(-5.0f - (float)h)); }
 
 template <bool TRANSPOSE> __device__ __forceinline__ void stage_rot(const bf16_t* Z, int r0, int coff, int posidx0, const float* ropeC, const float* ropeS, LAS unsigned char* dst, float scale, float lg2, bool decay) {
-    const int tid = threadIdx.x, j = tid >> 2, dq = tid & 3;
+    const int tid = opaque_tid(), j = tid >> 2, dq = tid & 3;
     const bf16_t* src = Z + (size_t)(r0 + j) * INC + coff + 16 * dq;
     const u32x4 a0 = *(const u32x4*)(src), a1 = *(const u32x4*)(src + 8), b0 = *(const u32x4*)(src + 64), b1 = *(const u32x4*)(src + 72);
     const float* cs = ropeC + (size_t)(posidx0 + j) * 64 + 16 * dq; const float* sn = ropeS + (size_t)(posidx0 + j) * 64 + 16 * dq;
@@ -396,7 +471,7 @@
     }
 }
 __device__ __forceinline__ void stage_vt(const bf16_t* Z, int r0, int coff, LAS unsigned char* dst) {
-    const int tid = threadIdx.x, j = tid >> 2, eq = tid & 3;
+    const int tid = opaque_tid(), j = tid >> 2, eq = tid & 3;
     const bf16_t* src = Z + (size_t)(r0 + j) * INC + coff + 32 * eq;
     LAS bf16_t* d = (LAS bf16_t*)dst;
 #pragma unroll
@@ -406,7 +481,7 @@
 }
 
 __device__ __forceinline__ void r1_unit(const Args& a, LAS unsigned char* lds, int unit) {
-    const int tid = threadIdx.x, lane = tid & 63, w = tid >> 6, fr = lane & 15, fq = lane >> 4;
+    const int tid = opaque_tid(), lane = tid & 63, w = tid >> 6, fr = lane & 15, fq = lane >> 4;
     const int bh = unit >> 4, c = unit & 15, b = bh >> 3, h = bh & 7;
     const bf16_t* Z = (const bf16_t*)(a.ws + WS_Z); const float* ropeC = (const float*)(a.ws + WS_ROPE); const float* ropeS = ropeC + 2056 * 64;
     const int r0 = b * TP + c * 128; const float lg2 = ret_lg2(h);
@@ -428,7 +503,7 @@
 }
 
 __device__ __forceinline__ void r2_unit(const Args& a, LAS unsigned char* lds, int bh, int c) {
-    const int tid = threadIdx.x, lane = tid & 63, w = tid >> 6, fr = lane & 15, fq = lane >> 4;
+    const int tid = opaque_tid(), lane = tid & 63, w = tid >> 6, fr = lane & 15, fq = lane >> 4;
     const int b = bh >> 3, h = bh & 7;
     const bf16_t* Z = (const bf16_t*)(a.ws + WS_Z); const float* ropeC = (const float*)(a.ws + WS_ROPE); const float* ropeS = ropeC + 2056 * 64;
     const int r0 = b * TP + c * 128; const float lg2 = ret_lg2(h);
@@ -449,16 +524,21 @@
             for (int k = 0; k < 8; ++k) { const float* p = kv + (size_t)j * 16384 + k * 2048; v0[k] = *(const f32x4*)(p); v1[k] = *(const f32x4*)(p + 16384); }
 #pragma unroll
             for (int k = 0; k < 8; ++k) s[k] = s[k] * cd2 + (v0[k] * cd + v1[k]); }
-        for (; j < c; ++j) {
-#pragma unroll
-            for (int k = 0; k < 8; ++k) { const f32x4 v = *(const f32x4*)(kv + (size_t)j * 16384 + k * 2048); s[k] = s[k] * cd + v; } }
+        for (; j < c; ++j) { f32x4 v0[8];
+#pragma unroll
+            for (int k = 0; k < 8; ++k) v0[k] = *(const f32x4*)(kv + (size_t)j * 16384 + k * 2048);
+#pragma unroll
+            for (int k = 0; k < 8; ++k) s[k] = s[k] * cd + v0[k]; }
 #pragma unroll
         for (int k = 0; k < 8; ++k) { const int idx = tid + 512 * k, e = idx >> 5, d4 = (idx & 31) * 4; u32x2 wv; wv.x = pk2(s[k][0], s[k][1]); wv.y = pk2(s[k][2], s[k][3]);
             *(LAS u32x2*)(ST + (e * RP + d4) * 2) = wv; }
         if (c == 15) {
             float* so = a.out + O_SRP + (size_t)bh * 16384;
-#pragma unroll
-            for (int k = 0; k < 8; ++k) { const f32x4 v = *(const f32x4*)(kv + (size_t)15 * 16384 + k * 2048); const f32x4 f = s[k] * cd + v;
+            f32x4 vl[8];
+#pragma unroll
+            for (int k = 0; k < 8; ++k) vl[k] = *(const f32x4*)(kv + (size_t)15 * 16384 + k * 2048);
+#pragma unroll
+            for (int k = 0; k < 8; ++k) { const f32x4 f = s[k] * cd + vl[k];
                 const int idx = tid + 512 * k, e = idx >> 5, d4 = (idx & 31) * 4;
                 so[(d4 + 0) * 128 + e] = f[0]; so[(d4 + 1) * 128 + e] = f[1]; so[(d4 + 2) * 128 + e] = f[2]; so[(d4 + 3) * 128 + e] = f[3]; }
         }
@@ -503,8 +583,11 @@
     s2 += __shfl_xor(s2, 16); s2 += __shfl_xor(s2, 32);
     const float rstd = rsqrtf(s2 * (1.0f / 128.0f) + GN_EPS);
     const int row = r0 + il; const float* gn = a.in[10] + h * RD; const bf16_t* gz = Z + (size_t)row * INC + ZG + h * RD; bf16_t* mix = (bf16_t*)(a.ws + WS_MIX) + (size_t)row * DM + h * RD;
-#pragma unroll
-    for (int t = 0; t < 8; ++t) { const int e0 = 16 * t + 4 * fq; const f32x4 gg = *(const f32x4*)(gn + e0); const u32x2 gw = *(const u32x2*)(gz + e0);
+    f32x4 ggv[8]; u32x2 gwv[8];
+#pragma unroll
+    for (int t = 0; t < 8; ++t) { const int e0 = 16 * t + 4 * fq; ggv[t] = *(const f32x4*)(gn + e0); gwv[t] = *(const u32x2*)(gz + e0); }
+#pragma unroll
+    for (int t = 0; t < 8; ++t) { const int e0 = 16 * t + 4 * fq; const f32x4 gg = ggv[t]; const u32x2 gw = gwv[t];
         const float g0 = bflo(gw.x), g1 = bfhi(gw.x), g2 = bflo(gw.y), g3 = bfhi(gw.y);
         u32x2 wv; wv.x = pk2(silu_f(g0) * o[t][0] * rstd * gg[0], silu_f(g1) * o[t][1] * rstd * gg[1]); wv.y = pk2(silu_f(g2) * o[t][2] * rstd * gg[2], silu_f(g3) * o[t][3] * rstd * gg[3]);
         *(u32x2*)(mix + e0) = wv; }
@@ -512,7 +595,7 @@
 }
 
 __device__ __forceinline__ void rs_unit(const Args& a, LAS unsigned char* lds, int unit) {
-    const int tid = threadIdx.x, lane = tid & 63, w = tid >> 6;
+    const int tid = opaque_tid(), lane = tid & 63, w = tid >> 6;
     const int bs = unit >> 3, h = unit & 7; const float lg2 = ret_lg2(h);
     const bf16_t* Z = (const bf16_t*)(a.ws + WS_Z); const float* ropeC = (const float*)(a.ws + WS_ROPE); const float* ropeS = ropeC + 2056 * 64;
     const int r0 = MP + bs * TS;
@@ -571,15 +654,16 @@
         const float mu = wave_sum(o[0] + o[1]) * (1.0f / 128.0f); o[0] -= mu; o[1] -= mu;
         const float rstd = rsqrtf(wave_sum(o[0] * o[0] + o[1] * o[1]) * (1.0f / 128.0f) + GN_EPS);
         const int row = r0 + i;
-#pragma unroll
-        for (int q = 0; q < 2; ++q) { const int e = lane + 64 * q; const float g = bf2f(Z[(size_t)row * INC + ZG + h * RD + e]);
-            ((bf16_t*)(a.ws + WS_MIX))[(size_t)row * DM + h * RD + e] = (bf16_t)f2bf(silu_f(g) * o[q] * rstd * a.in[10][h * RD + e]); }
+        const float gA = bf2f(Z[(size_t)row * INC + ZG + h * RD + lane]), gB = bf2f(Z[(size_t)row * INC + ZG + h * RD + lane + 64]);
+        const float nA = a.in[10][h * RD + lane], nB = a.in[10][h * RD + lane + 64];
+        ((bf16_t*)(a.ws + WS_MIX))[(size_t)row * DM + h * RD + lane] = (bf16_t)f2bf(silu_f(gA) * o[0] * rstd * nA);
+        ((bf16_t*)(a.ws + WS_MIX))[(size_t)row * DM + h * RD + lane + 64] = (bf16_t)f2bf(silu_f(gB) * o[1] * rstd * nB);
     }
     __syncthreads();
 }
 
 __device__ __forceinline__ void conv_block(const Args& a, int blk) {
-    const int tid = threadIdx.x, grp = tid >> 7, c = (tid & 127) * 8;
+    const int tid = opaque_tid(), grp = tid >> 7, c = (tid & 127) * 8;
     const int r0 = blk * 36 + grp * 9;
     const bf16_t* Z = (const bf16_t*)(a.ws + WS_Z);
     u32x4 cgv[11], hnv[11], bgv[9];
@@ -624,7 +708,7 @@
 }
 
 __device__ __forceinline__ void sa_unit(const Args& a, LAS unsigned char* lds, int unit) {
-    const int tid = threadIdx.x, lane = tid & 63, w = tid >> 6;
+    const int tid = opaque_tid(), lane = tid & 63, w = tid >> 6;
     const int bs = unit >> 2, h = unit & 3;
     LAS float* SL = (LAS float*)lds;
     LAS float* PT = SL + 2048;
@@ -759,7 +843,7 @@
     extern __shared__ __attribute__((aligned(16))) unsigned char lds_raw[];
     LAS unsigned char* lds = (LAS unsigned char*)lds_raw;
     cg::grid_group grid = cg::this_grid();
-    const int tid = threadIdx.x, lane = tid & 63, wave = tid >> 6, G = gridDim.x, bid = blockIdx.x;
+    const int tid = opaque_tid(), lane = tid & 63, wave = tid >> 6, G = gridDim.x, bid = blockIdx.x;
     unsigned char* ws = a.ws;
     float* ctlf = (float*)(ws + WS_CTL);
     const int lo = a.lo, hi = a.hi;
@@ -792,26 +876,29 @@
     SEAM(1);
     RLOOP(2) {
     if (IN(2)) {
-        for (int u = bid; u < BP * RH * 16; u += G) r1_unit(a, lds, u);
-        for (int u = bid; u < BS * RH; u += G) rs_unit(a, lds, u);
-        for (int r = bid; r < MT / 36; r += G) conv_block(a, r);
+        for (int rp = 0; rp < REPS(20); ++rp) for (int u = bid; u < BP * RH * 16; u += G) r1_unit(a, lds, u);
+        for (int rp = 0; rp < REPS(21); ++rp) for (int u = bid; u < BS * RH; u += G) rs_unit(a, lds, u);
+        for (int rp = 0; rp < REPS(22); ++rp) for (int r = bid; r < MT / 36; r += G) conv_block(a, r);
     }
     SEAM(2);
     if (IN(3)) {
-        for (int u = bid; u < BP * RH * 16; u += G) { const int v = u & 255, bh = v >> 3, c = (u < 256) ? (v & 7) : 15 - (v & 7); r2_unit(a, lds, bh, c); }
+        for (int rp = 0; rp < REPS(23); ++rp) for (int u = bid; u < BP * RH * 16; u += G) { const int v = u & 255, bh = v >> 3, c = (u < 256) ? (v & 7) : 15 - (v & 7); r2_unit(a, lds, bh, c); }
     }
     RSYNC(2);
     }
     SEAM(3);
     if (IN(4)) {
-        pg8::Gemm g{(const bf16_t*)(ws + WS_MIX), (const bf16_t*)(ws + WS_WMO), DM, DM, DM}; pg8::StaticOrder S; S.init(MT, DM, G, bid);
-        pg8::EpiRes E{a.in[0], a.in[1], (float*)(ws + WS_X), (bf16_t*)(ws + WS_X1B), ctlf + CW_SSQ1}; pg8::gemm_phase<pg8::EpiRes, pg8::StaticOrder, true>(lds, g, S, E);
+        { pg8::Gemm g{(const bf16_t*)(ws + WS_MIX), (const bf16_t*)(ws + WS_WMO), DM, DM, DM}; pg8::StaticOrder S; S.init(MP, DM, G, bid);
+          pg8::EpiRes E{a.in[0], a.in[1], (float*)(ws + WS_X), (bf16_t*)(ws + WS_X1B), ctlf + CW_SSQ1}; pg8::gemm_phase<pg8::EpiRes, pg8::StaticOrder, true>(lds, g, S, E); }
+        { SEpiRes E{a.in[1], (float*)(ws + WS_X) + (size_t)MP * DM, (bf16_t*)(ws + WS_X1B) + (size_t)MP * DM, ctlf + CW_SSQ1 + MP};
+          for (int t = bid; t < 256; t += G) small_gemm(lds, (const bf16_t*)(ws + WS_MIX) + (size_t)MP * DM, DM, (const bf16_t*)(ws + WS_WMO), DM, DM, t, E); }
     }
     SEAM(4);
-    if (IN(5)) RLOOP(5) {
-        pg8::Gemm g{(const bf16_t*)(ws + WS_X1B), (const bf16_t*)(ws + WS_WXQ), DM, DM, DM}; pg8::StaticOrder S; S.init(MT, DM, G, bid);
-        pg8::EpiBf16 E{(bf16_t*)(ws + WS_Q), DM, ctlf + CW_SSQ1, QSCALE}; pg8::gemm_phase<pg8::EpiBf16, pg8::StaticOrder, true>(lds, g, S, E);
-        RSYNC(5);
+    if (IN(5)) {
+        { pg8::Gemm g{(const bf16_t*)(ws + WS_X1B), (const bf16_t*)(ws + WS_WXQ), DM, DM, DM}; pg8::StaticOrder S; S.init(MP, DM, G, bid);
+          pg8::EpiBf16 E{(bf16_t*)(ws + WS_Q), DM, ctlf + CW_SSQ1, QSCALE}; pg8::gemm_phase<pg8::EpiBf16, pg8::StaticOrder, true>(lds, g, S, E); }
+        { SEpiBf16 E{(bf16_t*)(ws + WS_Q) + (size_t)MP * DM, ctlf + CW_SSQ1 + MP, QSCALE};
+          for (int t = bid; t < 256; t += G) small_gemm(lds, (const bf16_t*)(ws + WS_X1B) + (size_t)MP * DM, DM, (const bf16_t*)(ws + WS_WXQ), DM, DM, t, E); }
     }
     SEAM(5);
     if (IN(6)) {
@@ -834,8 +921,10 @@
     }
     SEAM(6);
     if (IN(7)) {
-        pg8::Gemm g{(const bf16_t*)(ws + WS_AO), (const bf16_t*)(ws + WS_WXO), DM, DM, DM}; pg8::StaticOrder S; S.init(MT, DM, G, bid);
-        pg8::EpiRes E{(const float*)(ws + WS_X), (const float*)(ws + WS_X) + (size_t)MP * DM, (float*)(ws + WS_X), (bf16_t*)(ws + WS_X2B), ctlf + CW_SSQ2}; pg8::gemm_phase<pg8::EpiRes, pg8::StaticOrder, true>(lds, g, S, E);
+        { pg8::Gemm g{(const bf16_t*)(ws + WS_AO), (const bf16_t*)(ws + WS_WXO), DM, DM, DM}; pg8::StaticOrder S; S.init(MP, DM, G, bid);
+          pg8::EpiRes E{(const float*)(ws + WS_X), (const float*)(ws + WS_X) + (size_t)MP * DM, (float*)(ws + WS_X), (bf16_t*)(ws + WS_X2B), ctlf + CW_SSQ2}; pg8::gemm_phase<pg8::EpiRes, pg8::StaticOrder, true>(lds, g, S, E); }
+        { SEpiRes E{(const float*)(ws + WS_X) + (size_t)MP * DM, (float*)(ws + WS_X) + (size_t)MP * DM, (bf16_t*)(ws + WS_X2B) + (size_t)MP * DM, ctlf + CW_SSQ2 + MP};
+          for (int t = bid; t < 256; t += G) small_gemm(lds, (const bf16_t*)(ws + WS_AO) + (size_t)MP * DM, DM, (const bf16_t*)(ws + WS_WXO), DM, DM, t, E); }
     }
     SEAM(7);
     if (IN(8)) RLOOP(8) {
@@ -845,15 +934,20 @@
     }
     SEAM(8);
     if (IN(9)) {
-        pg8::Gemm g{(const bf16_t*)(ws + WS_HFF), (const bf16_t*)(ws + WS_WD), DFF, DFF, DFF}; pg8::StaticOrder S; S.init(MT, DM, G, bid);
-        pg8::EpiRes E{(const float*)(ws + WS_X), (const float*)(ws + WS_X) + (size_t)MP * DM, a.out + O_Y, nullptr, ctlf + CW_SSQ3}; pg8::gemm_phase<pg8::EpiRes, pg8::StaticOrder, true>(lds, g, S, E);
+        { pg8::Gemm g{(const bf16_t*)(ws + WS_HFF), (const bf16_t*)(ws + WS_WD), DFF, DFF, DFF}; pg8::StaticOrder S; S.init(MP, DM, G, bid);
+          pg8::EpiRes E{(const float*)(ws + WS_X), (const float*)(ws + WS_X) + (size_t)MP * DM, a.out + O_Y, nullptr, ctlf + CW_SSQ3}; pg8::gemm_phase<pg8::EpiRes, pg8::StaticOrder, true>(lds, g, S, E); }
+        { SEpiRes E{(const float*)(ws + WS_X) + (size_t)MP * DM, a.out + O_Y + (size_t)MP * DM, nullptr, ctlf + CW_SSQ3 + MP};
+          for (int t = bid; t < 256; t += G) small_gemm(lds, (const bf16_t*)(ws + WS_HFF) + (size_t)MP * DFF, DFF, (const bf16_t*)(ws + WS_WD), DFF, DFF, t, E); }
     }
     SEAM(9);
     if (IN(10)) {
         const float* ssq = ctlf + CW_SSQ3; const float* fg = a.in[22];
         for (int m = bid * 8 + wave; m < MT; m += G * 8) { const float rstd = rsqrtf(ssq[m] * (1.0f / DM) + RMS_EPS); f32x4* y = (f32x4*)(a.out + O_Y + (size_t)m * DM) + lane;
-#pragma unroll
-            for (int j = 0; j < 8; ++j) { const f32x4 gg = ((const f32x4*)fg)[lane + 64 * j]; f32x4 v = y[64 * j]; v = v * rstd * gg; y[64 * j] = v; } }
+            f32x4 v[8], gg[8];
+#pragma unroll
+            for (int j = 0; j < 8; ++j) { gg[j] = ((const f32x4*)fg)[lane + 64 * j]; v[j] = y[64 * j]; }
+#pragma unroll
+            for (int j = 0; j < 8; ++j) y[64 * j] = v[j] * rstd * gg[j]; }
     }
 #undef IN
 #undef SEAM
```

Result: faster. 1.735 ms (-7.5%).
